# Kernel tuning notes

Hardware: AMD Instinct MI355X
Metric: run time of the kernel (lower is better)

The kernel has to match this reference:

```python
"""Hybrid diffusion / flow-matching trunk: one inference step serving two request groups with shared weights.

Layers (DEPTH = 4):
  even layers: one combined input projection -> bidirectional chunked GLA heads (4)
               || bidirectional chunkwise retention heads (4) -> concat -> one output projection
  odd layers : multi-head latent attention (8 heads, low-rank compressed KV, decoupled rotary key)
  every layer: squared-ReLU MLP; sandwich RMSNorm around each sub-layer; adaLN shift/scale/gate
               from SiLU(c) for latent tokens or SiLU(c_ctx) for context tokens.
Context tokens read only context tokens; latent tokens read all context + all latent tokens
(softmax: one softmax over [context keys, latent keys]; scans: latent scan starts from the
final context state of the same direction). Latent positions: 2-D axial rotary on the grid
(row = t // GRID_W, col = t % GRID_W); context carries no position.

Inputs: x_prompt (BATCH, SEQ, D_MODEL); x_sample (DEC_BATCH, DEC_SEQ, D_MODEL);
  cache_ckv (DEC_BATCH, N_ODD, PAST_LEN, KV_LORA); cache_kpe (DEC_BATCH, N_ODD, PAST_LEN, QK_ROPE);
  state_gla (DEC_BATCH, N_EVEN, 2, H_A, DK_A, DV_A); state_ret (DEC_BATCH, N_EVEN, 2, H_B, DK_B, DV_B);
  c (DEC_BATCH, D_MODEL); c_ctx (D_MODEL,); then the weights.
Returns (y_prompt, y_sample, new_ckv, new_kpe, new_state_gla, new_state_ret):
  y_prompt (BATCH, SEQ, D_MODEL), y_sample (DEC_BATCH, DEC_SEQ, D_MODEL),
  new_ckv (BATCH, N_ODD, SEQ, KV_LORA), new_kpe (BATCH, N_ODD, SEQ, QK_ROPE),
  new_state_gla (BATCH, N_EVEN, 2, H_A, DK_A, DV_A), new_state_ret (BATCH, N_EVEN, 2, H_B, DK_B, DV_B)
  (axis 2 of scan states: 0 = forward direction, 1 = backward direction).
"""
import jax, jax.numpy as jnp
from jax import lax
import numpy as np

D_MODEL = 1024
BATCH = 16
SEQ = 256
DEPTH = 4
DEC_BATCH = 8
DEC_SEQ = 2048
PAST_LEN = 256

GRID_W = 64
N_EVEN = (DEPTH + 1) // 2
N_ODD = DEPTH // 2
D_FF = 4 * D_MODEL
EPS = 1e-6
ROPE_BASE = 10000.0
CHUNK = 64
Q_BLOCK = 128
H_A = 4
DK_A = 64
DV_A = 128
GATE_RANK = 16
GATE_NORM = 16.0
H_B = 4
DK_B = 64
DV_B = 128
H_C = 8
Q_LORA = 256
KV_LORA = 256
QK_NOPE = 128
QK_ROPE = 64
V_HEAD_C = 128
A_QK = H_A * DK_A
A_V = H_A * DV_A
B_QK = H_B * DK_B
B_V = H_B * DV_B
EVEN_SPLITS = (A_QK, A_QK, A_V, A_V, 2 * GATE_RANK, B_QK, B_QK, B_V, B_V)
EVEN_IN = 2 * A_QK + 2 * A_V + 2 * GATE_RANK + 2 * B_QK + 2 * B_V
EVEN_OUT = A_V + B_V
ODD_SPLITS = (Q_LORA, KV_LORA, QK_ROPE)
ODD_IN = Q_LORA + KV_LORA + QK_ROPE


def rms_norm(x, g=None):
    xf = x.astype(jnp.float32)
    y = xf * lax.rsqrt(jnp.mean(jnp.square(xf), axis=-1, keepdims=True) + EPS)
    if g is not None:
        y = y * g.astype(jnp.float32)
    return y.astype(x.dtype)


def split_cols(x, sizes):
    return jnp.split(x, np.cumsum(sizes)[:-1].tolist(), axis=-1)


def ada_mod(cond, w_ada, b_ada):
    m = jnp.einsum('bd,de->be', jax.nn.silu(cond), w_ada) + b_ada
    return jnp.split(m[:, None, :], 6, axis=-1)


def pre_norm_mod(x, g, shift, scale):
    return rms_norm(x, g) * (1.0 + scale) + shift


def post_norm_residual(x, y, g, gate):
    return x + gate * rms_norm(y, g)


def sq_relu_mlp(h, w1, w2):
    u = jax.nn.relu(jnp.einsum('bld,df->blf', h, w1))
    return jnp.einsum('blf,fd->bld', jnp.square(u), w2)


def axial_rope(rows, rot_dim):
    row = jnp.repeat(jnp.arange(rows), GRID_W).astype(jnp.float32)
    col = jnp.tile(jnp.arange(GRID_W), rows).astype(jnp.float32)
    n_freq = rot_dim // 4
    inv = ROPE_BASE ** (-jnp.arange(n_freq, dtype=jnp.float32) / n_freq)
    ang = jnp.concatenate([row[:, None] * inv, col[:, None] * inv], axis=-1)
    return jnp.cos(ang), jnp.sin(ang)


def apply_rope(x, cos, sin):
    half = x.shape[-1] // 2
    xf = x.astype(jnp.float32)
    x1, x2 = xf[..., :half], xf[..., half:]
    c, s = cos[None, :, None, :], sin[None, :, None, :]
    return jnp.concatenate([x1 * c - x2 * s, x1 * s + x2 * c], axis=-1).astype(x.dtype)


def chunked_gated_scan(q, k, v, log_a, s0):
    '''S_t = diag(exp(log_a_t)) S_{t-1} + k_t^T v_t ; o_t = q_t S_t, in chunkwise form.
    q, k, log_a (B, L, H, dk); v (B, L, H, dv); s0 (B, H, dk, dv). Returns o (B, L, H, dv), S_final.'''
    nb, L, H, _ = q.shape
    dv = v.shape[-1]
    n = L // CHUNK

    def to_chunks(t):
        t = t.astype(jnp.float32).reshape(nb, n, CHUNK, H, t.shape[-1])
        return jnp.transpose(t, (1, 0, 3, 2, 4))

    qc, kc, vc, gc = to_chunks(q), to_chunks(k), to_chunks(v), to_chunks(log_a)
    causal_in_chunk = jnp.tril(jnp.ones((CHUNK, CHUNK), dtype=bool))

    def step(S, inp):
        qi, ki, vi, gi = inp
        b = jnp.cumsum(gi, axis=2)
        b_last = b[:, :, -1:, :]
        q_dec = qi * jnp.exp(b)
        k_inv = ki * jnp.exp(-b)
        a = jnp.where(causal_in_chunk, jnp.einsum('bhik,bhjk->bhij', q_dec, k_inv), 0.0)
        o = jnp.einsum('bhik,bhkv->bhiv', q_dec, S) + jnp.einsum('bhij,bhjv->bhiv', a, vi)
        k_up = ki * jnp.exp(b_last - b)
        S_new = jnp.exp(b_last[:, :, 0, :])[..., None] * S + jnp.einsum('bhjk,bhjv->bhkv', k_up, vi)
        return S_new, o

    S_fin, oc = lax.scan(step, s0.astype(jnp.float32), (qc, kc, vc, gc))
    o = jnp.transpose(oc, (1, 0, 3, 2, 4)).reshape(nb, L, H, dv)
    return o.astype(q.dtype), S_fin


def bidir_scan(q, k, v, log_a_fwd, log_a_bwd, s_fwd, s_bwd):
    flip = lambda t: jnp.flip(t, axis=1)
    o_f, S_f = chunked_gated_scan(q, k, v, log_a_fwd, s_fwd)
    o_b, S_b = chunked_gated_scan(flip(q), flip(k), flip(v), flip(log_a_bwd), s_bwd)
    return o_f + flip(o_b), S_f, S_b


def even_mixer(h, w_in, w_gk2, b_gk2, gla_norm, ret_decay, w_out, s_gla, s_ret, rope):
    '''GLA heads || retention heads. h (B, L, D); s_gla (B, 2, H_A, DK_A, DV_A); s_ret (B, 2, H_B, DK_B, DV_B).'''
    nb, L, _ = h.shape
    proj = jnp.einsum('bld,de->ble', h, w_in)
    qa, ka, va, ga, gk_lr, qb, kb, vb, gb = split_cols(proj, EVEN_SPLITS)
    qa = qa.reshape(nb, L, H_A, DK_A) * DK_A ** -0.5
    ka = ka.reshape(nb, L, H_A, DK_A)
    va = va.reshape(nb, L, H_A, DV_A)
    gate_pre = jnp.einsum('bldr,drk->bldk', gk_lr.reshape(nb, L, 2, GATE_RANK), w_gk2) + b_gk2
    log_a = (jax.nn.log_sigmoid(gate_pre.astype(jnp.float32)) / GATE_NORM).reshape(nb, L, 2, H_A, DK_A)
    o_a, sa_f, sa_b = bidir_scan(qa, ka, va, log_a[:, :, 0], log_a[:, :, 1], s_gla[:, 0], s_gla[:, 1])
    o_a = rms_norm(o_a, gla_norm).reshape(nb, L, A_V) * jax.nn.silu(ga)
    qb = qb.reshape(nb, L, H_B, DK_B)
    kb = kb.reshape(nb, L, H_B, DK_B) * DK_B ** -0.5
    vb = vb.reshape(nb, L, H_B, DV_B)
    if rope is not None:
        qb, kb = apply_rope(qb, *rope), apply_rope(kb, *rope)
    log_g = -jnp.exp(ret_decay.astype(jnp.float32))
    g_f = jnp.broadcast_to(log_g[0][:, None], (nb, L, H_B, DK_B))
    g_b = jnp.broadcast_to(log_g[1][:, None], (nb, L, H_B, DK_B))
    o_b, sb_f, sb_b = bidir_scan(qb, kb, vb, g_f, g_b, s_ret[:, 0], s_ret[:, 1])
    o_b = rms_norm(o_b).reshape(nb, L, B_V) * jax.nn.silu(gb)
    y = jnp.einsum('ble,ed->bld', jnp.concatenate([o_a, o_b], axis=-1), w_out)
    return y, jnp.stack([sa_f, sa_b], axis=1), jnp.stack([sb_f, sb_b], axis=1)


def blocked_attention(q, k, v):
    nb, Lq, H, dq = q.shape
    dv = v.shape[-1]
    scale = dq ** -0.5
    kf, vf = k.astype(jnp.float32), v.astype(jnp.float32)
    qblocks = jnp.moveaxis(q.reshape(nb, Lq // Q_BLOCK, Q_BLOCK, H, dq), 1, 0)

    def one_block(qi):
        s = jnp.einsum('bqhd,bkhd->bhqk', qi.astype(jnp.float32), kf) * scale
        p = jax.nn.softmax(s, axis=-1)
        return jnp.einsum('bhqk,bkhv->bqhv', p, vf).astype(q.dtype)

    out = lax.map(one_block, qblocks)
    return jnp.moveaxis(out, 0, 1).reshape(nb, Lq, H, dv)


def mla_expand(ckv, kpe, w_kv_b, rope):
    nb, L, _ = ckv.shape
    kv = jnp.einsum('blr,re->ble', ckv, w_kv_b).reshape(nb, L, H_C, QK_NOPE + V_HEAD_C)
    k_pe = kpe[:, :, None, :]
    if rope is not None:
        k_pe = apply_rope(k_pe, *rope)
    k = jnp.concatenate([kv[..., :QK_NOPE], jnp.broadcast_to(k_pe, (nb, L, H_C, QK_ROPE))], axis=-1)
    return k, kv[..., QK_NOPE:]


def mla_mixer(h, w_in, q_a_norm, w_q_b, kv_a_norm, w_kv_b, w_out, rope, ckv_ctx=None, kpe_ctx=None):
    nb, L, _ = h.shape
    q_lat, ckv, kpe = split_cols(jnp.einsum('bld,de->ble', h, w_in), ODD_SPLITS)
    q = jnp.einsum('blr,re->ble', rms_norm(q_lat, q_a_norm), w_q_b).reshape(nb, L, H_C, QK_NOPE + QK_ROPE)
    ckv = rms_norm(ckv, kv_a_norm)
    k, v = mla_expand(ckv, kpe, w_kv_b, rope)
    if rope is not None:
        q = jnp.concatenate([q[..., :QK_NOPE], apply_rope(q[..., QK_NOPE:], *rope)], axis=-1)
    if ckv_ctx is not None:
        k_c, v_c = mla_expand(ckv_ctx, kpe_ctx, w_kv_b, None)
        k = jnp.concatenate([k_c, k], axis=1)
        v = jnp.concatenate([v_c, v], axis=1)
    o = blocked_attention(q, k, v)
    y = jnp.einsum('ble,ed->bld', o.reshape(nb, L, H_C * V_HEAD_C), w_out)
    return y, ckv, kpe


def setup_inputs(seed: int = 0) -> dict:
    key = jax.random.key(seed)
    ks = iter(jax.random.split(key, 32))
    nrm = lambda shape, scale: jax.random.normal(next(ks), shape, jnp.float32) * scale
    gain = lambda shape: 1.0 + nrm(shape, 0.05)
    decay_init = jnp.log(-jnp.log1p(-(2.0 ** (-5.0 - jnp.arange(H_B, dtype=jnp.float32)))))
    return {
        'x_prompt': nrm((BATCH, SEQ, D_MODEL), 1.0),
        'x_sample': nrm((DEC_BATCH, DEC_SEQ, D_MODEL), 1.0),
        'cache_ckv': nrm((DEC_BATCH, N_ODD, PAST_LEN, KV_LORA), 1.0),
        'cache_kpe': nrm((DEC_BATCH, N_ODD, PAST_LEN, QK_ROPE), 1.0),
        'state_gla': nrm((DEC_BATCH, N_EVEN, 2, H_A, DK_A, DV_A), 1.0),
        'state_ret': nrm((DEC_BATCH, N_EVEN, 2, H_B, DK_B, DV_B), 1.0),
        'c': nrm((DEC_BATCH, D_MODEL), 1.0),
        'c_ctx': nrm((D_MODEL,), 1.0),
        'w_ada': nrm((DEPTH, D_MODEL, 6 * D_MODEL), 0.5 * D_MODEL ** -0.5),
        'b_ada': nrm((DEPTH, 6 * D_MODEL), 0.02),
        'norm_mix_pre': gain((DEPTH, D_MODEL)),
        'norm_mix_post': gain((DEPTH, D_MODEL)),
        'norm_mlp_pre': gain((DEPTH, D_MODEL)),
        'norm_mlp_post': gain((DEPTH, D_MODEL)),
        'w_in_even': nrm((N_EVEN, D_MODEL, EVEN_IN), D_MODEL ** -0.5),
        'w_gk2': nrm((N_EVEN, 2, GATE_RANK, A_QK), GATE_RANK ** -0.5),
        'b_gk2': nrm((N_EVEN, 2, A_QK), 0.1),
        'gla_norm': gain((N_EVEN, DV_A)),
        'ret_decay': decay_init + nrm((N_EVEN, 2, H_B), 0.05),
        'w_out_even': nrm((N_EVEN, EVEN_OUT, D_MODEL), EVEN_OUT ** -0.5),
        'w_in_odd': nrm((N_ODD, D_MODEL, ODD_IN), D_MODEL ** -0.5),
        'q_a_norm': gain((N_ODD, Q_LORA)),
        'w_q_b': nrm((N_ODD, Q_LORA, H_C * (QK_NOPE + QK_ROPE)), Q_LORA ** -0.5),
        'kv_a_norm': gain((N_ODD, KV_LORA)),
        'w_kv_b': nrm((N_ODD, KV_LORA, H_C * (QK_NOPE + V_HEAD_C)), KV_LORA ** -0.5),
        'w_out_odd': nrm((N_ODD, H_C * V_HEAD_C, D_MODEL), (H_C * V_HEAD_C) ** -0.5),
        'w_mlp1': nrm((DEPTH, D_MODEL, D_FF), D_MODEL ** -0.5),
        'w_mlp2': nrm((DEPTH, D_FF, D_MODEL), D_FF ** -0.5),
    }


def reference(x_prompt, x_sample, cache_ckv, cache_kpe, state_gla, state_ret, c, c_ctx,
              w_ada, b_ada, norm_mix_pre, norm_mix_post, norm_mlp_pre, norm_mlp_post,
              w_in_even, w_gk2, b_gk2, gla_norm, ret_decay, w_out_even,
              w_in_odd, q_a_norm, w_q_b, kv_a_norm, w_kv_b, w_out_odd,
              w_mlp1, w_mlp2):
    n_lat = x_sample.shape[1]
    rows = n_lat // GRID_W
    rope_ret = axial_rope(rows, DK_B)
    rope_mla = axial_rope(rows, QK_ROPE)
    nb_ctx = x_prompt.shape[0]
    zero_gla = jnp.zeros((nb_ctx, 2, H_A, DK_A, DV_A), jnp.float32)
    zero_ret = jnp.zeros((nb_ctx, 2, H_B, DK_B, DV_B), jnp.float32)

    xc, xl = x_prompt, x_sample
    new_ckv, new_kpe, new_gla, new_ret = [], [], [], []
    for l in range(DEPTH):
        i = l // 2
        sh1c, sc1c, gt1c, sh2c, sc2c, gt2c = ada_mod(c_ctx[None, :], w_ada[l], b_ada[l])
        sh1l, sc1l, gt1l, sh2l, sc2l, gt2l = ada_mod(c, w_ada[l], b_ada[l])
        hc = pre_norm_mod(xc, norm_mix_pre[l], sh1c, sc1c)
        hl = pre_norm_mod(xl, norm_mix_pre[l], sh1l, sc1l)
        if l % 2 == 0:
            ew = (w_in_even[i], w_gk2[i], b_gk2[i], gla_norm[i], ret_decay[i], w_out_even[i])
            yc, sg, sr = even_mixer(hc, *ew, zero_gla, zero_ret, None)
            yl, _, _ = even_mixer(hl, *ew, state_gla[:, i], state_ret[:, i], rope_ret)
            new_gla.append(sg)
            new_ret.append(sr)
        else:
            ow = (w_in_odd[i], q_a_norm[i], w_q_b[i], kv_a_norm[i], w_kv_b[i], w_out_odd[i])
            yc, ckv_c, kpe_c = mla_mixer(hc, *ow, None)
            yl, _, _ = mla_mixer(hl, *ow, rope_mla, cache_ckv[:, i], cache_kpe[:, i])
            new_ckv.append(ckv_c)
            new_kpe.append(kpe_c)
        xc = post_norm_residual(xc, yc, norm_mix_post[l], gt1c)
        xl = post_norm_residual(xl, yl, norm_mix_post[l], gt1l)
        hc = pre_norm_mod(xc, norm_mlp_pre[l], sh2c, sc2c)
        hl = pre_norm_mod(xl, norm_mlp_pre[l], sh2l, sc2l)
        xc = post_norm_residual(xc, sq_relu_mlp(hc, w_mlp1[l], w_mlp2[l]), norm_mlp_post[l], gt2c)
        xl = post_norm_residual(xl, sq_relu_mlp(hl, w_mlp1[l], w_mlp2[l]), norm_mlp_post[l], gt2l)

    return (xc, xl, jnp.stack(new_ckv, axis=1), jnp.stack(new_kpe, axis=1),
            jnp.stack(new_gla, axis=1), jnp.stack(new_ret, axis=1))
```

## Files before the change

kernel.hip:

```cpp
#include <hip/hip_runtime.h>
#include <hip/hip_bf16.h>
#include <cstdio>
#include <cstdint>
namespace pg8 {
#define PG8_LAS __attribute__((address_space(3)))
typedef unsigned short bf16_t;
typedef short bf16x8 __attribute__((ext_vector_type(8)));
typedef float f32x4 __attribute__((ext_vector_type(4)));
typedef unsigned u32x4 __attribute__((ext_vector_type(4)));
constexpr int BM = 256, BK = 64, HALF = 128, HTB = HALF * BK * 2  , STAGE_BYTES = 8 * HTB, NXCD = 8, WGM = 8;

__host__ __device__ __forceinline__ int lds_byte(int r, int c) { const int st = (r >> 4) * 2 + (c >> 5), rr = r & 15, cc = c & 31, ob = rr * 64 + cc * 2; return st * 1024 + (ob ^ (((ob >> 9) & 1) << 5)); }
__host__ __device__ __forceinline__ void stage_rc(int b, int& R, int& C) { const int st = b / 1024, sb = b % 1024, swz = sb ^ (((sb >> 9) & 1) << 5); R = (st >> 1) * 16 + swz / 64; C = (st & 1) * 32 + (swz % 64) / 2; }
__host__ __device__ __forceinline__ int perm32(int rho) { const int n = rho >> 4, i = rho & 15; return 8 * (i >> 2) + 4 * n + (i & 3); }

struct Unit { int pm, pn, ks, kt0, nt; };
struct Gemm { const bf16_t* A; const bf16_t* Bt; int M, N, K; };

struct StaticOrder {
    int nM, nN, nwg, G, c, ntk;
    __host__ __device__ void init(int M, int N, int G_, int c_, int K) { nM = M / BM; nN = N / BM; nwg = nM * nN; G = G_; c = c_; ntk = K / BK; }
    __host__ __device__ bool next(int i, Unit& u) const {
        const long L = (long)i * G + c; if (L >= nwg) return false;
        int wgid = (int)L; { const int q = nwg / NXCD, r = nwg % NXCD, xcd = wgid % NXCD, off = wgid / NXCD; wgid = (xcd < r ? xcd * (q + 1) : r * (q + 1) + (xcd - r) * q) + off; }
        const int nig = WGM * nN, gid = wgid / nig, fm = gid * WGM, gsz = (nM - fm) < WGM ? (nM - fm) : WGM;
        u.pm = fm + ((wgid % nig) % gsz); u.pn = (wgid % nig) / gsz; u.ks = -1; u.kt0 = 0; u.nt = ntk; return true;
    }
    __device__ __forceinline__ void a_ready(const Unit&) const {}
    __device__ __forceinline__ void done(const Unit&) const {}
};


struct TailSplitOrder {
    int c, ntk, mode;
    __device__ void init(int c_, int K, int mode_) { c = c_; ntk = K / BK; mode = mode_; }
    __device__ bool next(int i, Unit& u) const {
        const int xcd = c & 7, j = c >> 3;
        const int round = mode == 2 ? i + 1 : i;
        if (round == 0) { u.pm = xcd * 8 + (j & 7); u.pn = j >> 3; u.ks = -1; u.kt0 = 0; u.nt = ntk; return true; }
        if (round == 1 && mode != 1) { u.pm = 64 + xcd * 2 + (j & 1); u.pn = (j >> 1) & 3; u.ks = j >> 3; u.nt = ntk >> 2; u.kt0 = u.ks * u.nt; return true; }
        return false;
    }
    __device__ __forceinline__ void a_ready(const Unit&) const {}
    __device__ __forceinline__ void done(const Unit&) const {}
};

typedef float f32x2c_t __attribute__((ext_vector_type(2))); typedef __bf16 bf16x2c_t __attribute__((ext_vector_type(2)));
__device__ __forceinline__ unsigned cvt_pk_bf16(float lo, float hi) { f32x2c_t v = {lo, hi}; bf16x2c_t b = __builtin_convertvector(v, bf16x2c_t); return __builtin_bit_cast(unsigned, b); }

template <int ACT> struct EpiBf16 {
    static constexpr bool PERM = true, AFTER_DRAIN = false;
    bf16_t* O; int ldc;
    __device__ __forceinline__ void operator()(const f32x4 (&acc)[2][2][4][2], const Unit& u, int wr, int wc, int fr, int fq) const {
        const int row0 = u.pm * BM + wr * 64 + fr; const int col0 = u.pn * BM + wc * 32 + 8 * fq;
#if defined(HYB_EPI_REP)
        for (int rep_ = 0; rep_ < HYB_EPI_REP; ++rep_) { asm volatile("" ::: "memory");
#endif
#pragma unroll
        for (int ai = 0; ai < 2; ++ai)
#pragma unroll
            for (int m = 0; m < 4; ++m) { bf16_t* rowp = O + (size_t)(row0 + ai * HALF + m * 16) * ldc + col0;
#pragma unroll
                for (int bj = 0; bj < 2; ++bj) { f32x4 v0 = acc[ai][bj][m][0], v1 = acc[ai][bj][m][1];
                    if (ACT == 1) {
#pragma unroll
                        for (int j = 0; j < 4; ++j) { const float a = fmaxf(v0[j], 0.f), b = fmaxf(v1[j], 0.f); v0[j] = a * a; v1[j] = b * b; } }
                    u32x4 w; w.x = cvt_pk_bf16(v0[0], v0[1]); w.y = cvt_pk_bf16(v0[2], v0[3]); w.z = cvt_pk_bf16(v1[0], v1[1]); w.w = cvt_pk_bf16(v1[2], v1[3]);
#if defined(HYB_NT_STORE)
                    __builtin_nontemporal_store(w, (u32x4*)(rowp + bj * HALF)); } }
#else
                    *(u32x4*)(rowp + bj * HALF) = w; } }
#endif
#if defined(HYB_EPI_REP)
        }
#endif
    }
};
struct EpiYsplit {
    static constexpr bool PERM = true, AFTER_DRAIN = false;
    bf16_t* Y; bf16_t* SL;
    __device__ __forceinline__ void operator()(const f32x4 (&acc)[2][2][4][2], const Unit& u, int wr, int wc, int fr, int fq) const {
        const int row0 = u.pm * BM + wr * 64 + fr; const int col0 = u.pn * BM + wc * 32 + 8 * fq;
        if (u.ks < 0) {
#pragma unroll
            for (int ai = 0; ai < 2; ++ai)
#pragma unroll
                for (int m = 0; m < 4; ++m) { bf16_t* rowp = Y + (size_t)(row0 + ai * HALF + m * 16) * 1024 + col0;
#pragma unroll
                    for (int bj = 0; bj < 2; ++bj) { const f32x4 v0 = acc[ai][bj][m][0], v1 = acc[ai][bj][m][1];
                        u32x4 w; w.x = cvt_pk_bf16(v0[0], v0[1]); w.y = cvt_pk_bf16(v0[2], v0[3]); w.z = cvt_pk_bf16(v1[0], v1[1]); w.w = cvt_pk_bf16(v1[2], v1[3]);
                        *(u32x4*)(rowp + bj * HALF) = w; } }
        } else {
            bf16_t* base = SL + (size_t)u.ks * (4096 * 1024);
#pragma unroll
            for (int ai = 0; ai < 2; ++ai)
#pragma unroll
                for (int m = 0; m < 4; ++m) { bf16_t* rowp = base + (size_t)(row0 - 16384 + ai * HALF + m * 16) * 1024 + col0;
#pragma unroll
                    for (int bj = 0; bj < 2; ++bj) { const f32x4 v0 = acc[ai][bj][m][0], v1 = acc[ai][bj][m][1];
                        u32x4 w; w.x = cvt_pk_bf16(v0[0], v0[1]); w.y = cvt_pk_bf16(v0[2], v0[3]); w.z = cvt_pk_bf16(v1[0], v1[1]); w.w = cvt_pk_bf16(v1[2], v1[3]);
                        *(u32x4*)(rowp + bj * HALF) = w; } }
        }
    }
};
struct EpiOddIn {
    static constexpr bool PERM = false, AFTER_DRAIN = true;
    bf16_t* QN; bf16_t* ACKV; float* KPERAW; float* out_ckv; float* out_kpe; const float* gq; const float* gkv; int li;
    __device__ __forceinline__ void fused(f32x4 (&acc)[2][2][4][2], const Unit& u, int wr, int wc, int fr, int fq, PG8_LAS unsigned char* lds, int wid, int lane) const {
        PG8_LAS float* P = (PG8_LAS float*)lds;
        if (u.pn < 2) {
#pragma unroll
            for (int ai = 0; ai < 2; ++ai)
#pragma unroll
                for (int m = 0; m < 4; ++m) { float s = 0.f;
#pragma unroll
                    for (int bj = 0; bj < 2; ++bj)
#pragma unroll
                        for (int n = 0; n < 2; ++n) { const f32x4 x = acc[ai][bj][m][n]; s += (x[0] * x[0] + x[1] * x[1]) + (x[2] * x[2] + x[3] * x[3]); }
                    s += __shfl_xor(s, 16); s += __shfl_xor(s, 32);
                    if (fq == 0) P[(ai * HALF + wr * 64 + m * 16 + fr) * 4 + wc] = s; }
        }
        asm volatile("s_waitcnt lgkmcnt(0)" ::: "memory"); __builtin_amdgcn_s_barrier(); asm volatile("" ::: "memory");
        if (u.pn < 2) {
            const float* gv = u.pn == 0 ? gq : gkv;
#pragma unroll
            for (int ai = 0; ai < 2; ++ai)
#pragma unroll
                for (int m = 0; m < 4; ++m) { const int r = ai * HALF + wr * 64 + m * 16 + fr; const int grow = u.pm * BM + r;
                    const float tot = (P[r * 4 + 0] + P[r * 4 + 1]) + (P[r * 4 + 2] + P[r * 4 + 3]);
                    const float rstd = 1.0f / sqrtf(tot * (1.0f / 256.0f) + 1e-6f);
                    const int drow = grow < 4096 ? grow : 4096 + ((grow - 4096) >> 11) * 2304 + 256 + ((grow - 4096) & 2047);
#pragma unroll
                    for (int bj = 0; bj < 2; ++bj)
#pragma unroll
                        for (int n = 0; n < 2; ++n) { const int col = bj * HALF + wc * 32 + n * 16 + 4 * fq; const f32x4 g = *(const f32x4*)(gv + col);
                            const f32x4 v = acc[ai][bj][m][n] * rstd * g;
                            unsigned long long w = (unsigned long long)cvt_pk_bf16(v[0], v[1]) | ((unsigned long long)cvt_pk_bf16(v[2], v[3]) << 32);
                            if (u.pn == 0) *(unsigned long long*)(QN + (size_t)grow * 256 + col) = w;
                            else { *(unsigned long long*)(ACKV + (size_t)drow * 256 + col) = w;
                                   if (grow < 4096) *(f32x4*)(out_ckv + ((size_t)((grow >> 8) * 2 + li) * 256 + (grow & 255)) * 256 + col) = v; } } }
        } else if (wc < 2) {
#pragma unroll
            for (int ai = 0; ai < 2; ++ai)
#pragma unroll
                for (int m = 0; m < 4; ++m) { const int r = ai * HALF + wr * 64 + m * 16 + fr; const int grow = u.pm * BM + r;
#pragma unroll
                    for (int n = 0; n < 2; ++n) { const int col = wc * 32 + n * 16 + 4 * fq; const f32x4 v = acc[ai][0][m][n];
                        *(f32x4*)(KPERAW + (size_t)grow * 64 + col) = v;
                        if (grow < 4096) *(f32x4*)(out_kpe + ((size_t)((grow >> 8) * 2 + li) * 256 + (grow & 255)) * 64 + col) = v; } }
        }
    }
};

template <class Epi, class Sched, bool ALIGN_EPI = false, bool SP2 = false>
__device__ __forceinline__ void gemm_phase(PG8_LAS unsigned char* lds, const Gemm g, const Sched& S, const Epi& E, const int tid) {
    const int  wid = __builtin_amdgcn_readfirstlane(tid >> 6), lane = tid & 63, wr = wid >> 2, wc = wid & 3, fr = lane & 15, fq = lane >> 4;
    const int K = g.K;
    unsigned voffA[2], voffB[2];
#pragma unroll
    for (int i = 0; i < 2; ++i) { int R, C; stage_rc(tid * 16 + i * 8192, R, C); const int Rb = Epi::PERM ? ((R & ~31) + perm32(R & 31)) : R;
        voffA[i] = (unsigned)(R * K + C) * 2u; voffB[i] = (unsigned)(Rb * K + C) * 2u; }
    const size_t kstep = (size_t)(BK * 2);
    const size_t hstep = (size_t)HALF * K * 2;
    const size_t tstep = 2 * hstep;
    const unsigned ldsw = (unsigned)wid * 1024u;
    const int aoff = lds_byte(wr * 64 + fr, fq * 8), boff = lds_byte(wc * 32 + fr, fq * 8);
#define PG8_SA(b, h) (((b) * 2 + (h)) * HTB)
#define PG8_SB(b, h) ((4 + (b) * 2 + (h)) * HTB)
#define PG8_STAGE(bufoff, gbase, voff) do { _Pragma("unroll") for (int _i = 0; _i < 2; ++_i) \
        __builtin_amdgcn_global_load_lds((const unsigned*)((const char*)(gbase) + (voff)[_i]), (PG8_LAS unsigned*)(lds + (bufoff) + ldsw + _i * 8192), 16, 0, 0); } while (0)
#define PG8_LDA(dst, b, h) do { _Pragma("unroll") for (int m = 0; m < 4; ++m) _Pragma("unroll") for (int k = 0; k < 2; ++k) dst[m][k] = *(const PG8_LAS bf16x8*)(lds + PG8_SA(b, h) + aoff + m * 2048 + k * 1024); } while (0)
#define PG8_LDB(dst, b, h) do { _Pragma("unroll") for (int n = 0; n < 2; ++n) _Pragma("unroll") for (int k = 0; k < 2; ++k) dst[n][k] = *(const PG8_LAS bf16x8*)(lds + PG8_SB(b, h) + boff + n * 2048 + k * 1024); } while (0)
#define PG8_MMA(ai, bj, At, Bt) do { __builtin_amdgcn_s_setprio(1); _Pragma("unroll") for (int m = 0; m < 4; ++m) _Pragma("unroll") for (int n = 0; n < 2; ++n) _Pragma("unroll") for (int k = 0; k < 2; ++k) \
        acc[ai][bj][m][n] = __builtin_amdgcn_mfma_f32_16x16x32_bf16(Bt[n][k], At[m][k], acc[ai][bj][m][n], 0, 0, 0); __builtin_amdgcn_s_setprio(0); } while (0)
#define PG8_WAIT_V(n) asm volatile("s_waitcnt vmcnt(" #n ")" ::: "memory")
#define PG8_WAIT_L(n) asm volatile("s_waitcnt lgkmcnt(" #n ")" ::: "memory")
#define PG8_BAR __builtin_amdgcn_s_barrier()
#define PG8_SCHED __builtin_amdgcn_sched_barrier(0)
    Unit cur, nxt; int ui = 0;
    if (!S.next(0, cur)) return;
    f32x4 acc[2][2][4][2];
#pragma unroll
    for (int a = 0; a < 2; ++a)
#pragma unroll
        for (int b = 0; b < 2; ++b)
#pragma unroll
            for (int m = 0; m < 4; ++m)
#pragma unroll
                for (int n = 0; n < 2; ++n) acc[a][b][m][n] = (f32x4){0.f, 0.f, 0.f, 0.f};
    bf16x8 At[4][2], B0[2][2], B1[2][2];
    const char* cA = (const char*)g.A + (size_t)cur.pm * tstep + (size_t)cur.kt0 * kstep; const char* cB = (const char*)g.Bt + (size_t)cur.pn * tstep + (size_t)cur.kt0 * kstep;
    S.a_ready(cur);
    if constexpr (SP2) {
        PG8_STAGE(PG8_SB(0, 0), cB, voffB); PG8_STAGE(PG8_SB(0, 1), cB + hstep, voffB); PG8_STAGE(PG8_SA(0, 0), cA, voffA); PG8_STAGE(PG8_SA(0, 1), cA + hstep, voffA);
        if (wr == 1) PG8_BAR;
        PG8_WAIT_V(2); PG8_BAR;
        PG8_STAGE(PG8_SB(1, 0), cB + kstep, voffB); PG8_STAGE(PG8_SA(1, 0), cA + kstep, voffA); PG8_STAGE(PG8_SB(1, 1), cB + hstep + kstep, voffB);
        PG8_WAIT_V(6); PG8_BAR;
    } else {
        PG8_STAGE(PG8_SB(0, 0), cB, voffB); PG8_STAGE(PG8_SA(0, 0), cA, voffA); PG8_STAGE(PG8_SB(0, 1), cB + hstep, voffB); PG8_STAGE(PG8_SA(0, 1), cA + hstep, voffA);
        if (wr == 1) PG8_BAR;
        PG8_WAIT_V(4); PG8_BAR;
        PG8_STAGE(PG8_SB(1, 0), cB + kstep, voffB); PG8_STAGE(PG8_SA(1, 0), cA + kstep, voffA); PG8_STAGE(PG8_SB(1, 1), cB + hstep + kstep, voffB);
        PG8_WAIT_V(6); PG8_BAR;
    }
    for (;;) {
        const bool has_next = S.next(ui + 1, nxt);
        const char* nA = has_next ? (const char*)g.A + (size_t)nxt.pm * tstep + (size_t)nxt.kt0 * kstep : cA; const char* nB = has_next ? (const char*)g.Bt + (size_t)nxt.pn * tstep + (size_t)nxt.kt0 * kstep : cB;
        const int nt = cur.nt;
        for (int t = 0; t < nt; t += 2) {
            const bool last = (t == nt - 2);
            const char* a1 = cA + (size_t)(t + 1) * kstep;
            const char* a2 = last ? nA : cA + (size_t)(t + 2) * kstep; const char* b2 = last ? nB : cB + (size_t)(t + 2) * kstep;
            const char* a3 = a2 + kstep; const char* b3 = b2 + kstep;
            if (last && has_next) S.a_ready(nxt);
            if constexpr (SP2) {
            PG8_LDB(B0, 0, 0); PG8_LDB(B1, 0, 1); PG8_SCHED; PG8_LDA(At, 0, 0); PG8_STAGE(PG8_SA(1, 1), a1 + hstep, voffA);
            PG8_WAIT_V(8); PG8_WAIT_L(0); PG8_BAR; PG8_MMA(0, 0, At, B0); PG8_MMA(0, 1, At, B1); PG8_BAR; PG8_SCHED;
            PG8_LDA(At, 0, 1); PG8_STAGE(PG8_SB(0, 0), b2, voffB); PG8_STAGE(PG8_SB(0, 1), b2 + hstep, voffB); PG8_STAGE(PG8_SA(0, 0), a2, voffA);
            PG8_WAIT_V(8); PG8_WAIT_L(0); PG8_BAR; PG8_MMA(1, 0, At, B0); PG8_MMA(1, 1, At, B1); PG8_BAR; PG8_SCHED;
            PG8_LDB(B0, 1, 0); PG8_LDB(B1, 1, 1); PG8_SCHED; PG8_LDA(At, 1, 0); PG8_STAGE(PG8_SA(0, 1), a2 + hstep, voffA);
            PG8_WAIT_V(8); PG8_WAIT_L(0); PG8_BAR; PG8_MMA(0, 0, At, B0); PG8_MMA(0, 1, At, B1); PG8_BAR; PG8_SCHED;
            PG8_LDA(At, 1, 1); PG8_STAGE(PG8_SB(1, 0), b3, voffB); PG8_STAGE(PG8_SB(1, 1), b3 + hstep, voffB); PG8_STAGE(PG8_SA(1, 0), a3, voffA);
            PG8_WAIT_V(8); PG8_WAIT_L(0); PG8_BAR; PG8_MMA(1, 0, At, B0); PG8_MMA(1, 1, At, B1); PG8_BAR; PG8_SCHED;
            } else {
            PG8_LDB(B0, 0, 0); PG8_SCHED; PG8_LDA(At, 0, 0); PG8_STAGE(PG8_SA(1, 1), a1 + hstep, voffA);
            PG8_WAIT_L(8); PG8_BAR; PG8_WAIT_L(0); PG8_MMA(0, 0, At, B0); PG8_BAR; PG8_SCHED;
            PG8_LDB(B1, 0, 1); PG8_STAGE(PG8_SB(0, 0), b2, voffB);
            PG8_BAR; PG8_WAIT_L(0); PG8_MMA(0, 1, At, B1); PG8_BAR;
            PG8_LDA(At, 0, 1); PG8_STAGE(PG8_SA(0, 0), a2, voffA);
            PG8_BAR; PG8_WAIT_L(0); PG8_MMA(1, 0, At, B0); PG8_BAR; PG8_SCHED;
            PG8_STAGE(PG8_SB(0, 1), b2 + hstep, voffB);
            PG8_WAIT_V(6); PG8_BAR; PG8_MMA(1, 1, At, B1); PG8_BAR;
            PG8_LDB(B0, 1, 0); PG8_SCHED; PG8_LDA(At, 1, 0); PG8_STAGE(PG8_SA(0, 1), a2 + hstep, voffA);
            PG8_WAIT_L(8); PG8_BAR; PG8_WAIT_L(0); PG8_MMA(0, 0, At, B0); PG8_BAR; PG8_SCHED;
            PG8_LDB(B1, 1, 1); PG8_STAGE(PG8_SB(1, 0), b3, voffB);
            PG8_BAR; PG8_WAIT_L(0); PG8_MMA(0, 1, At, B1); PG8_BAR;
            PG8_LDA(At, 1, 1); PG8_STAGE(PG8_SA(1, 0), a3, voffA);
            PG8_BAR; PG8_WAIT_L(0); PG8_MMA(1, 0, At, B0); PG8_BAR; PG8_SCHED;
            PG8_STAGE(PG8_SB(1, 1), b3 + hstep, voffB);
            PG8_WAIT_V(6); PG8_BAR; PG8_MMA(1, 1, At, B1); PG8_BAR;
            }
        }
        if constexpr (ALIGN_EPI) { if (wr == 0) PG8_BAR; }
        if constexpr (!Epi::AFTER_DRAIN) { E(acc, cur, wr, wc, fr, fq); S.done(cur); }
        if (!has_next) break;
#pragma unroll
        for (int a = 0; a < 2; ++a)
#pragma unroll
            for (int b = 0; b < 2; ++b)
#pragma unroll
                for (int m = 0; m < 4; ++m)
#pragma unroll
                    for (int n = 0; n < 2; ++n) acc[a][b][m][n] = (f32x4){0.f, 0.f, 0.f, 0.f};
        cur = nxt; cA = nA; cB = nB; ++ui;
        if constexpr (ALIGN_EPI) { if (wr == 1) PG8_BAR; }
    }
    PG8_WAIT_V(0);
    if constexpr (!ALIGN_EPI) { if (wr == 0) PG8_BAR; }
    PG8_BAR;
    if constexpr (Epi::AFTER_DRAIN) { E.fused(acc, cur, wr, wc, fr, fq, lds, wid, lane); S.done(cur); }
#undef PG8_SA
#undef PG8_SB
#undef PG8_STAGE
#undef PG8_LDA
#undef PG8_LDB
#undef PG8_MMA
#undef PG8_WAIT_V
#undef PG8_WAIT_L
#undef PG8_BAR
#undef PG8_SCHED
}
}

constexpr int NWAVES = 8;
constexpr int D = 1024, FF = 4096, M_CTX = 4096, M_LAT = 16384, M = M_CTX + M_LAT;
constexpr int L_LAT = 2048, L_CTX = 256, PAST = 256, LKV = PAST + L_LAT;
constexpr int MKV = M_CTX + 8 * LKV;
constexpr int EVEN_N = 3104, EVEN_NP = 3328, ODD_N = 576, ODD_NP = 768;
constexpr float EPS = 1e-6f;
constexpr int PC_QA = 0, PC_KA = 256, PC_VA = 512, PC_GA = 1024, PC_QB = 1536, PC_KB = 1792, PC_VB = 2048, PC_GB = 2560, PC_GK = 3072;
constexpr size_t OUT_Y = 0, OUT_CKV = 20971520, OUT_KPE = 23068672, OUT_SGLA = 23592960, OUT_SRET = 25690112;

constexpr size_t MiB = 1u << 20;
constexpr size_t WS_CTL = 0, CTL_ZERO_BYTES = 64 * 1024;
constexpr size_t WS_MOD = 1 * MiB;
constexpr size_t WS_ROPE = 2 * MiB;
constexpr size_t WS_KPE = 3 * MiB;
constexpr size_t WS_ACKV = 6 * MiB;
constexpr size_t WS_WINE = 18 * MiB;
constexpr size_t WS_WOUTE = 31 * MiB;
constexpr size_t WS_WINO = 35 * MiB;
constexpr size_t WS_WQB = 38 * MiB;
constexpr size_t WS_WKVB = 40 * MiB;
constexpr size_t WS_WOUTO = 42 * MiB;
constexpr size_t WS_W1 = 46 * MiB;
constexpr size_t WS_W2 = 78 * MiB;
constexpr size_t WS_HB = 110 * MiB;
constexpr size_t WS_Y = 150 * MiB;
constexpr size_t WS_BIG = 190 * MiB;
constexpr size_t WS_Q = WS_BIG, WS_KV = WS_BIG + 60 * MiB, WS_QN = WS_BIG + 148 * MiB;
constexpr size_t WS_SLAB = 350 * MiB;
constexpr size_t WS_END = 382 * MiB;

constexpr int RING_BYTES = 131072;
constexpr int LDS_MISC = 155648;
constexpr int LDS_BYTES = 163840;

#define GAS __attribute__((address_space(1)))
#define LAS __attribute__((address_space(3)))
typedef unsigned short bf16;
typedef unsigned v4u __attribute__((ext_vector_type(4)));
typedef unsigned v2u __attribute__((ext_vector_type(2)));
typedef float f32x4 __attribute__((ext_vector_type(4)));
typedef float f32x16 __attribute__((ext_vector_type(16)));
typedef short bf16x8 __attribute__((ext_vector_type(8)));
typedef short s16x4 __attribute__((ext_vector_type(4)));
#define LDS_WAIT() asm volatile("s_waitcnt lgkmcnt(0)" ::: "memory")
#define VM_WAIT() asm volatile("s_waitcnt vmcnt(0)" ::: "memory")
typedef float f32x2_t __attribute__((ext_vector_type(2))); typedef __bf16 bf16x2_t __attribute__((ext_vector_type(2)));
__device__ __forceinline__ unsigned pk2(float lo, float hi) { f32x2_t v = {lo, hi}; bf16x2_t b = __builtin_convertvector(v, bf16x2_t); return __builtin_bit_cast(unsigned, b); }
__device__ __forceinline__ unsigned f2bf(float f) { return pk2(f, f) & 0xffffu; }
__device__ __forceinline__ float bflo(unsigned w) { return __builtin_bit_cast(float, w << 16); }
__device__ __forceinline__ float bfhi(unsigned w) { return __builtin_bit_cast(float, w & 0xffff0000u); }
__device__ __forceinline__ float wave_sum(float v) {
#pragma unroll
    for (int o = 1; o < 64; o <<= 1) v += __shfl_xor(v, o);
    return v;
}
__device__ __forceinline__ float siluf(float x) { return x * __builtin_amdgcn_rcpf(1.0f + __expf(-x)); }

#define XB_TMO      128
#define XB_XCNT(j)  (256  + 64 * (j))
#define XB_XSUB(j)  (1280 + 64 * (j))
#define XB_XGEN(j)  (2304 + 64 * (j))
#define XB_TOP      3328
#define XB_TOPGEN   3392
#define XCD_BAR_WORDS 3456
#define XB_SPIN_CAP (1u << 20)
__device__ __forceinline__ unsigned xb_ld(unsigned* p)              { return __hip_atomic_load(p, __ATOMIC_RELAXED, __HIP_MEMORY_SCOPE_AGENT); }
__device__ __forceinline__ unsigned xb_add(unsigned* p, unsigned v) { return __hip_atomic_fetch_add(p, v, __ATOMIC_RELAXED, __HIP_MEMORY_SCOPE_AGENT); }
__device__ __forceinline__ unsigned xb_xcc_id() { return (unsigned)__builtin_amdgcn_s_getreg((3 << 11) | 20) & 0xFu; }
#define XB_SPIN(cond, bar) do { unsigned _sp = 0; while (cond) { __builtin_amdgcn_s_sleep(1); \
    if ((++_sp & 255u) == 0u) { if (xb_ld(&(bar)[XB_TMO])) break; if (_sp > XB_SPIN_CAP) { atomicAdd(&(bar)[XB_TMO], 1u); break; } } } } while (0)
struct XcdBarrier { unsigned* bar; unsigned x; volatile LAS unsigned* st; };
__device__ __forceinline__ XcdBarrier xcd_barrier_post(unsigned* bar, volatile LAS unsigned* st) {
    XcdBarrier b; b.bar = bar; b.x = xb_xcc_id(); b.st = st;
    if (threadIdx.x == 0) (void)xb_add(&bar[XB_XCNT(b.x)], 1u);
    return b;
}
__device__ __forceinline__ void xcd_barrier_complete(unsigned* bar, unsigned x, unsigned& nloc, unsigned& nx) {
    const unsigned G = gridDim.x * gridDim.y * gridDim.z;
    unsigned sum, cnt, mine, sp = 0u;
    for (;;) {
        sum = 0u; cnt = 0u; mine = 0u;
#pragma unroll
        for (unsigned j = 0; j < 16; ++j) { const unsigned c = xb_ld(&bar[XB_XCNT(j)]); sum += c; cnt += (c > 0u) ? 1u : 0u; mine = (j == x) ? c : mine; }
        if (sum == G) break;
        __builtin_amdgcn_s_sleep(1);
        if ((++sp & 255u) == 0u) { if (xb_ld(&bar[XB_TMO])) break; if (sp > XB_SPIN_CAP) { atomicAdd(&bar[XB_TMO], 1u); break; } }
    }
    nloc = mine > 0u ? mine : 1u; nx = cnt > 0u ? cnt : 1u;
}
__device__ __forceinline__ void xcd_barrier(const XcdBarrier& b) {
    asm volatile("s_waitcnt vmcnt(0)" ::: "memory");
    __syncthreads();
    if (threadIdx.x == 0) {
        unsigned* bar = b.bar;
        __builtin_amdgcn_s_waitcnt(0);
        unsigned nloc = b.st[0], nx = b.st[1];
        if (nloc == 0u) { xcd_barrier_complete(bar, b.x, nloc, nx); b.st[0] = nloc; b.st[1] = nx; }
        const unsigned old = xb_add(&bar[XB_XSUB(b.x)], 1u);
        const unsigned gen = old / nloc;
        if (old + 1u == (gen + 1u) * nloc) {
            __builtin_amdgcn_fence(__ATOMIC_RELEASE, "agent");
            asm volatile("s_waitcnt vmcnt(0)" ::: "memory");
            const unsigned og = xb_add(&bar[XB_TOP], 1u);
            const unsigned tg = og / nx;
            if (og + 1u == (tg + 1u) * nx) xb_add(&bar[XB_TOPGEN], 1u);
            else XB_SPIN(xb_ld(&bar[XB_TOPGEN]) == tg, bar);
            __builtin_amdgcn_fence(__ATOMIC_ACQUIRE, "agent");
            xb_add(&bar[XB_XGEN(b.x)], 1u);
            asm volatile("s_waitcnt vmcnt(0)" ::: "memory");
        } else {
            XB_SPIN(xb_ld(&bar[XB_XGEN(b.x)]) == gen, bar);
            __builtin_amdgcn_fence(__ATOMIC_ACQUIRE, "agent");
            asm volatile("s_waitcnt vmcnt(0)" ::: "memory");
        }
    }
    __syncthreads();
}

struct Params { const float* in[28]; float* out; unsigned char* ws; int ph_lo, ph_hi, use_bar, pad; };
enum { I_XP = 0, I_XS, I_CCKV, I_CKPE, I_SGLA, I_SRET, I_C, I_CCTX, I_WADA, I_BADA, I_NMIXPRE, I_NMIXPOST, I_NMLPPRE, I_NMLPPOST,
       I_WINE, I_WGK2, I_BGK2, I_GLAN, I_RDEC, I_WOUTE, I_WINO, I_QAN, I_WQB, I_KVAN, I_WKVB, I_WOUTO, I_W1, I_W2 };
struct Frame { LAS unsigned char* lds; int tid, lane, wave, vcu, G, bid; };
constexpr int LDS_PT = LDS_MISC + 256;
__device__ __forceinline__ const void* ldp(LAS unsigned char* lds, int i) {
    const volatile LAS unsigned* p = (const volatile LAS unsigned*)(lds + LDS_PT) + 2 * i;
    const unsigned lo = __builtin_amdgcn_readfirstlane(p[0]), hi = __builtin_amdgcn_readfirstlane(p[1]);
    return (const void*)(const GAS void*)(((unsigned long long)hi << 32) | lo);
}
#define PIN(i) ((const float*)ldp(F.lds, (i)))
#define POUT ((float*)ldp(F.lds, 28))
#define PWS ((unsigned char*)ldp(F.lds, 29))

__device__ __forceinline__ void p0_transpose_item(const float* W, int K, int N, bf16* WT, int kb, int n0, int dn0, LAS float* scr, int lane) {
    const int k0 = 64 * kb;
#pragma unroll 8
    for (int i = 0; i < 32; ++i) { const int kk = 2 * i + (lane >> 5); scr[kk * 33 + (lane & 31)] = W[(size_t)(k0 + kk) * N + n0 + (lane & 31)]; }
    LDS_WAIT(); asm volatile("" ::: "memory");
    const int c = lane & 7;
#pragma unroll
    for (int j = 0; j < 4; ++j) { const int n = (lane >> 3) + 8 * j; const LAS float* s = scr + (8 * c) * 33 + n;
        v4u o; o.x = pk2(s[0 * 33], s[1 * 33]); o.y = pk2(s[2 * 33], s[3 * 33]); o.z = pk2(s[4 * 33], s[5 * 33]); o.w = pk2(s[6 * 33], s[7 * 33]);
        *(GAS v4u*)(WT + (size_t)(dn0 + n) * K + k0 + 8 * c) = o; }
    LDS_WAIT(); asm volatile("" ::: "memory");
}
__device__ __forceinline__ int even_col_map(int n0) { return n0 < 1536 ? n0 : (n0 < 1568 ? 3072 + (n0 - 1536) : n0 - 32); }

__device__ __forceinline__ void setup_work(Frame& F, const Params& P, int wgi, int nwg, int lmask, int emask, int omask) {
    unsigned char* ws = PWS;
    LAS float* scr = (LAS float*)(F.lds + F.wave * 16384);
    __syncthreads();
    {
        LAS float* S = (LAS float*)(F.lds);
        LAS float* R = (LAS float*)(F.lds + 40960);
        { const float* cp_ = PIN(I_C); const float* cc_ = PIN(I_CCTX);
          for (int i = F.tid; i < 9 * 1024; i += 512) { const int n = i >> 10, d = i & 1023; const float cv = n < 8 ? cp_[n * 1024 + d] : cc_[d]; S[i] = siluf(cv); } }
        const float* wada_ = PIN(I_WADA); const float* bada_ = PIN(I_BADA);
        __syncthreads();
        const int nl = __builtin_popcount(lmask);
        for (int uu = wgi; uu < nl * 64; uu += nwg) {
            int li_ = uu >> 6, l = 0; { int m_ = lmask; for (int k_ = 0; k_ < 4; ++k_) { if (m_ & 1) { if (li_ == 0) { l = k_; break; } --li_; } m_ >>= 1; } }
            const int cb = (uu & 63) * 96;
            if (F.tid < 384) {
                const int c4 = (F.tid % 24) * 4, part = F.tid / 24;
                const float* Wp = wada_ + ((size_t)l * 1024 + part * 64) * 6144 + cb + c4;
                f32x4 a[9];
#pragma unroll
                for (int n = 0; n < 9; ++n) a[n] = (f32x4){0.f, 0.f, 0.f, 0.f};
#pragma unroll 4
                for (int d = 0; d < 64; ++d) { const f32x4 w = *(const f32x4*)(Wp + (size_t)d * 6144);
#pragma unroll
                    for (int n = 0; n < 9; ++n) a[n] += w * S[n * 1024 + part * 64 + d]; }
#pragma unroll
                for (int n = 0; n < 9; ++n) *(LAS f32x4*)(R + (part * 9 + n) * 96 + c4) = a[n];
            }
            __syncthreads();
            for (int i = F.tid; i < 9 * 96; i += 512) { const int n = i / 96, c = i % 96; float s = 0.f;
#pragma unroll
                for (int p = 0; p < 16; ++p) s += R[(p * 9 + n) * 96 + c];
                ((float*)(ws + WS_MOD))[((size_t)l * 9 + n) * 6144 + cb + c] = s + bada_[l * 6144 + cb + c]; }
            __syncthreads();
        }
    }
    {
        const int wk = wgi * NWAVES + F.wave, NW = nwg * NWAVES; int base = 0;
#define SEG(sel, count, ...) do { if (sel) { for (int q = (wk + NW - base % NW) % NW; q < (count); q += NW) { __VA_ARGS__; } base += (count); } } while (0)
        const int I_E = (1024 / 64) * (EVEN_N / 32), I_OE = 16 * 32, I_O = 16 * (ODD_N / 32), I_QB = 4 * 48, I_KVB = 4 * 64, I_M1 = 16 * 128, I_M2 = 64 * 32;
#pragma unroll
        for (int l = 0; l < 2; ++l) {
            SEG((emask >> l) & 1, I_E, { const int nb = EVEN_N / 32, kb = q / nb, n0 = (q % nb) * 32;
                p0_transpose_item(PIN(I_WINE) + (size_t)l * 1024 * EVEN_N, 1024, EVEN_N, (bf16*)(ws + WS_WINE) + (size_t)l * EVEN_NP * 1024, kb, n0, even_col_map(n0), scr, F.lane); });
            SEG((emask >> l) & 1, I_OE, { const int kb = q / 32, n0 = (q % 32) * 32;
                p0_transpose_item(PIN(I_WOUTE) + (size_t)l * 1024 * 1024, 1024, 1024, (bf16*)(ws + WS_WOUTE) + (size_t)l * 1024 * 1024, kb, n0, n0, scr, F.lane); });
            SEG((omask >> l) & 1, I_O, { const int nb = ODD_N / 32, kb = q / nb, n0 = (q % nb) * 32;
                p0_transpose_item(PIN(I_WINO) + (size_t)l * 1024 * ODD_N, 1024, ODD_N, (bf16*)(ws + WS_WINO) + (size_t)l * ODD_NP * 1024, kb, n0, n0, scr, F.lane); });
            SEG((omask >> l) & 1, I_QB, { const int kb = q / 48, n0 = (q % 48) * 32;
                p0_transpose_item(PIN(I_WQB) + (size_t)l * 256 * 1536, 256, 1536, (bf16*)(ws + WS_WQB) + (size_t)l * 1536 * 256, kb, n0, n0, scr, F.lane); });
            SEG((omask >> l) & 1, I_KVB, { const int kb = q / 64, n0 = (q % 64) * 32;
                p0_transpose_item(PIN(I_WKVB) + (size_t)l * 256 * 2048, 256, 2048, (bf16*)(ws + WS_WKVB) + (size_t)l * 2048 * 256, kb, n0, n0, scr, F.lane); });
            SEG((omask >> l) & 1, I_OE, { const int kb = q / 32, n0 = (q % 32) * 32;
                p0_transpose_item(PIN(I_WOUTO) + (size_t)l * 1024 * 1024, 1024, 1024, (bf16*)(ws + WS_WOUTO) + (size_t)l * 1024 * 1024, kb, n0, n0, scr, F.lane); });
        }
#pragma unroll
        for (int l = 0; l < 4; ++l) {
            SEG((lmask >> l) & 1, I_M1, { const int kb = q / 128, n0 = (q % 128) * 32;
                p0_transpose_item(PIN(I_W1) + (size_t)l * 1024 * 4096, 1024, 4096, (bf16*)(ws + WS_W1) + (size_t)l * 4096 * 1024, kb, n0, n0, scr, F.lane); });
            SEG((lmask >> l) & 1, I_M2, { const int kb = q / 32, n0 = (q % 32) * 32;
                p0_transpose_item(PIN(I_W2) + (size_t)l * 4096 * 1024, 4096, 1024, (bf16*)(ws + WS_W2) + (size_t)l * 1024 * 4096, kb, n0, n0, scr, F.lane); });
        }
#undef SEG
    }
    const int gt = wgi * 512 + F.tid, NGT = nwg * 512;
#pragma unroll
    for (int l = 0; l < 2; ++l) {
        if ((emask >> l) & 1) for (int i = gt; i < 224 * 128; i += NGT) *(GAS v4u*)((bf16*)(ws + WS_WINE) + ((size_t)l * EVEN_NP + EVEN_N) * 1024 + (size_t)i * 8) = (v4u){0u, 0u, 0u, 0u};
        if ((omask >> l) & 1) for (int i = gt; i < 192 * 128; i += NGT) *(GAS v4u*)((bf16*)(ws + WS_WINO) + ((size_t)l * ODD_NP + ODD_N) * 1024 + (size_t)i * 8) = (v4u){0u, 0u, 0u, 0u};
    }
}
__device__ __forceinline__ void p0_prologue(Frame& F, const Params& P) {
    unsigned char* ws = PWS;
    setup_work(F, P, F.vcu, F.G, 0x5, 0x3, 0x0);
    const int gt = F.vcu * 512 + F.tid, NGT = F.G * 512;
    for (int i = gt; i < 2048 * 32; i += NGT) { const int t = i >> 5, j = i & 31; const float inv = powf(10000.0f, -(float)(j & 15) / 16.0f);
        const float ang = (float)(j < 16 ? (t >> 6) : (t & 63)) * inv;
        ((float*)(ws + WS_ROPE))[i] = cosf(ang); ((float*)(ws + WS_ROPE))[65536 + i] = sinf(ang); }
}

__device__ __forceinline__ void row_y(f32x4 (&yv)[4], const bf16* Y, const bf16* SL, int row, int l4) {
    if (row < 16384) {
#pragma unroll
        for (int j = 0; j < 4; ++j) { const v2u yw = *(const v2u*)(Y + (size_t)row * D + l4 + 256 * j); yv[j] = (f32x4){bflo(yw.x), bfhi(yw.x), bflo(yw.y), bfhi(yw.y)}; }
    } else {
        const bf16* sp = SL + (size_t)(row - 16384) * D + l4;
#pragma unroll
        for (int j = 0; j < 4; ++j) { const v2u w0 = *(const v2u*)(sp + 256 * j), w1 = *(const v2u*)(sp + 4194304 + 256 * j), w2 = *(const v2u*)(sp + 2 * 4194304 + 256 * j), w3 = *(const v2u*)(sp + 3 * 4194304 + 256 * j);
            yv[j] = ((f32x4){bflo(w0.x), bfhi(w0.x), bflo(w0.y), bfhi(w0.y)} + (f32x4){bflo(w1.x), bfhi(w1.x), bflo(w1.y), bfhi(w1.y)}) +
                    ((f32x4){bflo(w2.x), bfhi(w2.x), bflo(w2.y), bfhi(w2.y)} + (f32x4){bflo(w3.x), bfhi(w3.x), bflo(w3.y), bfhi(w3.y)}); }
    }
}
struct RowVec { f32x4 gp[4], gt[4], gq[4], sc[4], sh[4]; };
__device__ __forceinline__ void row_post(f32x4 (&v)[4], const f32x4 (&yv)[4], const RowVec& R) {
    float s = 0.f;
#pragma unroll
    for (int j = 0; j < 4; ++j) s += (yv[j][0] * yv[j][0] + yv[j][1] * yv[j][1]) + (yv[j][2] * yv[j][2] + yv[j][3] * yv[j][3]);
    const float rstd = __builtin_amdgcn_rsqf(wave_sum(s) * (1.0f / 1024.0f) + EPS);
#pragma unroll
    for (int j = 0; j < 4; ++j) v[j] = v[j] + R.gt[j] * ((yv[j] * rstd) * R.gp[j]);
}
__device__ __forceinline__ void row_pass(Frame& F, const float* xa, const float* xb, bool xin_f32, bf16* XB, const bf16* Y, const bf16* SL, const float* g_post, const float* gate,
                                         const float* g_pre, const float* scale, const float* shift, bf16* H, bool has_post, bool has_pre) {
    const int gw = F.vcu * NWAVES + F.wave, NGW = F.G * NWAVES, l4 = F.lane * 4;
    RowVec R; int ncur = -1;
#pragma unroll
    for (int j = 0; j < 4; ++j) { R.gp[j] = has_post ? *(const f32x4*)(g_post + l4 + 256 * j) : (f32x4){0.f, 0.f, 0.f, 0.f}; R.gq[j] = has_pre ? *(const f32x4*)(g_pre + l4 + 256 * j) : (f32x4){0.f, 0.f, 0.f, 0.f};
        R.gt[j] = R.gp[j]; R.sc[j] = R.gp[j]; R.sh[j] = R.gp[j]; }
    for (int blk = gw; blk * 10 < M; blk += NGW) for (int i = 0; i < 10; i += 2) {
        const int row0 = blk * 10 + i; if (row0 >= M) break;
        const int n = row0 < M_CTX ? 8 : ((row0 - M_CTX) >> 11);
        if (n != ncur) { ncur = n;
#pragma unroll
            for (int j = 0; j < 4; ++j) { const int c = l4 + 256 * j;
                if (has_post) R.gt[j] = *(const f32x4*)(gate + (size_t)n * 6144 + c);
                if (has_pre) { R.sc[j] = *(const f32x4*)(scale + (size_t)n * 6144 + c); R.sh[j] = *(const f32x4*)(shift + (size_t)n * 6144 + c); } } }
        f32x4 v[2][4], yv[2][4];
#pragma unroll
        for (int q = 0; q < 2; ++q) { const int row = row0 + q;
            if (xin_f32) { const float* xr = row < M_CTX ? xa + (size_t)row * D : xb + (size_t)(row - M_CTX) * D;
#pragma unroll
                for (int j = 0; j < 4; ++j) v[q][j] = *(const f32x4*)(xr + l4 + 256 * j);
            } else {
#pragma unroll
                for (int j = 0; j < 4; ++j) { const v2u xw = *(const v2u*)(XB + (size_t)row * D + l4 + 256 * j); v[q][j] = (f32x4){bflo(xw.x), bfhi(xw.x), bflo(xw.y), bfhi(xw.y)}; }
            }
            if (has_post) row_y(yv[q], Y, SL, row, l4); }
#pragma unroll
        for (int q = 0; q < 2; ++q) { const int row = row0 + q;
            if (has_post) {
                row_post(v[q], yv[q], R);
#pragma unroll
                for (int j = 0; j < 4; ++j) *(v2u*)(XB + (size_t)row * D + l4 + 256 * j) = (v2u){pk2(v[q][j][0], v[q][j][1]), pk2(v[q][j][2], v[q][j][3])};
            }
            if (has_pre) {
                float s = 0.f;
#pragma unroll
                for (int j = 0; j < 4; ++j) s += (v[q][j][0] * v[q][j][0] + v[q][j][1] * v[q][j][1]) + (v[q][j][2] * v[q][j][2] + v[q][j][3] * v[q][j][3]);
                const float rstd = __builtin_amdgcn_rsqf(wave_sum(s) * (1.0f / 1024.0f) + EPS);
#pragma unroll
                for (int j = 0; j < 4; ++j) { const f32x4 h = ((v[q][j] * rstd) * R.gq[j]) * (1.0f + R.sc[j]) + R.sh[j];
                    *(v2u*)(H + (size_t)row * D + l4 + 256 * j) = (v2u){pk2(h[0], h[1]), pk2(h[2], h[3])}; }
            } }
    }
}
__device__ __forceinline__ void row_pass_final(Frame& F, const XcdBarrier& bar, const bf16* XB, float* OUT, const bf16* Y, const bf16* SL, const float* g_post, const float* gate) {
    const int gw = F.vcu * NWAVES + F.wave, l4 = F.lane * 4;
    v2u xw[10][4];
#pragma unroll
    for (int i = 0; i < 10; ++i) { const int row = gw * 10 + i;
        if (row < M) {
#pragma unroll
            for (int j = 0; j < 4; ++j) xw[i][j] = *(const v2u*)(XB + (size_t)row * D + l4 + 256 * j);
        } }
    xcd_barrier(bar);
    RowVec R; int ncur = -1;
#pragma unroll
    for (int j = 0; j < 4; ++j) { R.gp[j] = *(const f32x4*)(g_post + l4 + 256 * j); R.gt[j] = R.gp[j]; }
#pragma unroll
    for (int i = 0; i < 10; ++i) { const int row = gw * 10 + i;
        if (row < M) {
            const int n = row < M_CTX ? 8 : ((row - M_CTX) >> 11);
            if (n != ncur) { ncur = n;
#pragma unroll
                for (int j = 0; j < 4; ++j) R.gt[j] = *(const f32x4*)(gate + (size_t)n * 6144 + l4 + 256 * j); }
            f32x4 v[4], yv[4];
#pragma unroll
            for (int j = 0; j < 4; ++j) v[j] = (f32x4){bflo(xw[i][j].x), bfhi(xw[i][j].x), bflo(xw[i][j].y), bfhi(xw[i][j].y)};
            row_y(yv, Y, SL, row, l4); row_post(v, yv, R);
#pragma unroll
            for (int j = 0; j < 4; ++j) *(f32x4*)(OUT + (size_t)row * D + l4 + 256 * j) = v[j];
        } }
}

__device__ __forceinline__ int crow(int r, int hi) { return (r & 3) + 8 * (r >> 2) + 4 * hi; }
__device__ __forceinline__ unsigned cvtpk(float lo, float hi) { return pk2(lo, hi); }
#define SBAR() __builtin_amdgcn_sched_barrier(0)
__device__ __forceinline__ int vst_row(int k, int NB) { const int kk = (k & ~0xC) | ((k & 4) << 1) | ((k & 8) >> 1); return (kk >> 3) * NB * 512 + (kk & 7) * 64; }
__device__ __forceinline__ int vst(int k, int c, int NB) { return vst_row(k, NB) + (c >> 5) * 512 + (c & 31) * 2; }
__device__ __forceinline__ int v_rd_base(int lane) { return ((lane & 3) << 3) | (((lane >> 2) & 3) << 6) | (((lane >> 4) & 1) << 5) | (((lane >> 5) & 1) << 8); }
template <int OFF> __device__ __forceinline__ s16x4 tr_read(unsigned vb) { s16x4 r; asm volatile("ds_read_b64_tr_b16 %0, %1 offset:%2" : "=&v"(r) : "v"(vb), "i"(OFF) : "memory"); return r; }
#define PKF(L, H) ((bf16x8){L[0], L[1], L[2], L[3], H[0], H[1], H[2], H[3]})
#define PK4(P, BASE, OUT) do { unsigned a0_ = cvtpk(P[BASE + 0], P[BASE + 1]), a1_ = cvtpk(P[BASE + 2], P[BASE + 3]);   \
    unsigned b0_ = cvtpk(P[BASE + 4], P[BASE + 5]), b1_ = cvtpk(P[BASE + 6], P[BASE + 7]);                              \
    auto r0_ = __builtin_amdgcn_permlane32_swap(a0_, b0_, false, false); auto r1_ = __builtin_amdgcn_permlane32_swap(a1_, b1_, false, false); \
    v4u w_ = {r0_[0], r1_[0], r0_[1], r1_[1]}; OUT = __builtin_bit_cast(bf16x8, w_); } while (0)
__device__ __forceinline__ float fexp(float x) { return __builtin_amdgcn_exp2f(x * 1.4426950408889634f); }
__device__ __forceinline__ float logsig(float x) { return fminf(x, 0.f) - 0.6931471805599453f * __builtin_amdgcn_logf(1.0f + __builtin_amdgcn_exp2f(-1.4426950408889634f * fabsf(x))); }

constexpr int SC_QD = 0, SC_KI = 8192, SC_VT = 16384, SC_ST = 32768, SC_BT = 49152, SC_GK = 65536, SC_TOT = 69632, SC_DL = 71680, SC_W2 = 71936;
__device__ __forceinline__ void scan_phase(Frame& F, const Params& P, int li) {
    unsigned char* ws = PWS;
    const bf16* PROJ = (const bf16*)(ws + WS_BIG);
    const float* ROPE = (const float*)(ws + WS_ROPE);
    LAS unsigned char* G = F.lds;
    const unsigned gaddr = (unsigned)(uintptr_t)G;
    const int ri = F.wave >> 2, dq = F.wave & 3;
    for (int u0 = F.bid; u0 < 256; u0 += F.G) for (int kk_ = 0; kk_ < (u0 < 128 ? 1 : 2); ++kk_) {
        __syncthreads();
        const bool lat = u0 < 128; const int u = lat ? u0 : 2 * (u0 - 128) + kk_;
        const int sb = u >> 4, hh = (u >> 1) & 7, dir = u & 1;
        const int L = lat ? L_LAT : L_CTX, row0 = lat ? M_CTX + sb * L_LAT : sb * L_CTX, NC = L / 64;
        const bool gla = hh < 4; const int h = hh & 3;
        const int qc = (gla ? PC_QA : PC_QB) + h * 64, kc = (gla ? PC_KA : PC_KB) + h * 64, vc = (gla ? PC_VA : PC_VB) + h * 128, gkc = PC_GK + dir * 16;
        bf16* OUT = (bf16*)(ws + (dir == 0 ? WS_Y : WS_HB));
        const float* rdec_p = PIN(I_RDEC); const float* wgk2_p = PIN(I_WGK2); const float* bgk2_p = PIN(I_BGK2);
        const float lgr = gla ? 0.f : -fexp(rdec_p[(li * 2 + dir) * 4 + h]);
        f32x16 sacc; v4u w2f = {0u, 0u, 0u, 0u}; float gbias = 0.f;
        { int t0_ = F.tid; asm volatile("" : "+v"(t0_)); const int lane = t0_ & 63, r32 = lane & 31, hi = lane >> 5;
          if (gla && F.wave < 4) { const int kcol = h * 64 + 32 * (F.wave & 1) + r32; const float* wp_ = wgk2_p + ((size_t)(li * 2 + dir) * 16 + 8 * hi) * 256 + kcol;
              w2f = (v4u){pk2(wp_[0], wp_[256]), pk2(wp_[512], wp_[768]), pk2(wp_[1024], wp_[1280]), pk2(wp_[1536], wp_[1792])};
              gbias = bgk2_p[(li * 2 + dir) * 256 + kcol]; }
          if (!gla && t0_ < 64) ((LAS float*)(G + SC_DL))[t0_] = fexp(64.0f * lgr);
          const float* S0 = (gla ? PIN(I_SGLA) : PIN(I_SRET)) + ((size_t)((sb * 2 + li) * 2 + dir) * 4 + h) * 8192;
          if (lat) {
#pragma unroll
              for (int r = 0; r < 16; ++r) sacc[r] = S0[(32 * ri + crow(r, hi)) * 128 + 32 * dq + r32];
          } else sacc = f32x16{};
#pragma unroll
          for (int r = 0; r < 16; r += 2) { const unsigned w = pk2(sacc[r], sacc[r + 1]);
              LAS unsigned char* sp_ = G + SC_ST + (hi + 4 * ri) * 2048 + dq * 512 + r32 * 2 + ((r >> 3) & 1) * 4096 + ((r & 3) + 4 * ((r >> 2) & 1)) * 64;
              *(LAS unsigned short*)sp_ = (unsigned short)w; *(LAS unsigned short*)(sp_ + 64) = (unsigned short)(w >> 16); } }
        v2u pq0, pq1, pk0, pk1; v4u pv0, pv1; v4u pga = {0u, 0u, 0u, 0u};
#define SC_TOK(s, i) (dir == 0 ? 64 * (s) + (i) : L - 1 - (64 * (s) + (i)))
#define SC_LOAD(s) do { const unsigned ro_ = (unsigned)(row0 + SC_TOK(s, sti)) * (unsigned)(EVEN_NP * 2); const char* pc_ = (const char*)PROJ; \
        pq0 = *(const v2u*)(pc_ + (ro_ + (unsigned)(qc + 4 * c4) * 2u)); pq1 = *(const v2u*)(pc_ + (ro_ + (unsigned)(qc + 32 + 4 * c4) * 2u)); \
        pk0 = *(const v2u*)(pc_ + (ro_ + (unsigned)(kc + 4 * c4) * 2u)); pk1 = *(const v2u*)(pc_ + (ro_ + (unsigned)(kc + 32 + 4 * c4) * 2u)); \
        pv0 = *(const v4u*)(pc_ + (ro_ + (unsigned)(vc + 16 * c4) * 2u)); pv1 = *(const v4u*)(pc_ + (ro_ + (unsigned)(vc + 16 * c4 + 8) * 2u)); \
        if (gla && F.wave < 4) pga = *(const v4u*)(pc_ + ((unsigned)(row0 + SC_TOK(s, 32 * (F.wave >> 1) + (lane & 31))) * (unsigned)(EVEN_NP * 2) + (unsigned)(gkc + 8 * (lane >> 5)) * 2u)); } while (0)
        { int t0_ = F.tid; asm volatile("" : "+v"(t0_)); const int sti = t0_ >> 3, c4 = t0_ & 7, lane = t0_ & 63; SC_LOAD(0); }
        for (int s = 0; s < NC; ++s) {
            int tid_o = F.tid; asm volatile("" : "+v"(tid_o));
            const int lane = tid_o & 63, r32 = lane & 31, hi = lane >> 5, sti = tid_o >> 3, c4 = tid_o & 7;
            const int tok = SC_TOK(s, sti);
            if (gla) {
                __syncthreads();
                float cs[16]; float tsum = 0.f; const int th = F.wave >> 1, kq = 32 * (F.wave & 1) + r32;
                if (F.wave < 4) {
                    f32x16 gp;
#pragma unroll
                    for (int r = 0; r < 16; ++r) gp[r] = gbias;
                    gp = __builtin_amdgcn_mfma_f32_32x32x16_bf16(__builtin_bit_cast(bf16x8, pga), __builtin_bit_cast(bf16x8, w2f), gp, 0, 0, 0);
                    float g4[4], o4[4];
#pragma unroll
                    for (int j = 0; j < 4; ++j) { float run = 0.f;
#pragma unroll
                        for (int e = 0; e < 4; ++e) { run += logsig(gp[4 * j + e]) * (1.0f / 16.0f); cs[4 * j + e] = run; }
                        g4[j] = run; }
#pragma unroll
                    for (int j = 0; j < 4; ++j) o4[j] = __shfl_xor(g4[j], 32);
                    float acc_ = 0.f;
#pragma unroll
                    for (int j = 0; j < 4; ++j) { const float off = acc_ + (hi ? o4[j] : 0.f);
#pragma unroll
                        for (int e = 0; e < 4; ++e) cs[4 * j + e] += off;
                        acc_ += g4[j] + o4[j]; }
                    tsum = acc_;
                    if (hi == 0) ((LAS float*)(G + SC_TOT))[th * 64 + kq] = tsum;
                }
                LDS_WAIT(); __syncthreads();
                if (F.wave < 4) {
                    const float t0v = ((LAS float*)(G + SC_TOT))[kq]; const float pre = th ? t0v : 0.f;
#pragma unroll
                    for (int r = 0; r < 16; ++r) ((LAS float*)(G + SC_BT))[(32 * th + crow(r, hi)) * 64 + kq] = pre + cs[r];
                    if (th == 1 && hi == 0) ((LAS float*)(G + SC_DL))[kq] = fexp(pre + tsum);
                }
                LDS_WAIT(); __syncthreads();
            } else { __syncthreads(); }
            {
                float q[8], kk[8];
                q[0] = bflo(pq0.x); q[1] = bfhi(pq0.x); q[2] = bflo(pq0.y); q[3] = bfhi(pq0.y); q[4] = bflo(pq1.x); q[5] = bfhi(pq1.x); q[6] = bflo(pq1.y); q[7] = bfhi(pq1.y);
                kk[0] = bflo(pk0.x); kk[1] = bfhi(pk0.x); kk[2] = bflo(pk0.y); kk[3] = bfhi(pk0.y); kk[4] = bflo(pk1.x); kk[5] = bfhi(pk1.x); kk[6] = bflo(pk1.y); kk[7] = bfhi(pk1.y);
                if (gla) {
                    const f32x4 x0 = *(const LAS f32x4*)((LAS float*)(G + SC_BT) + sti * 64 + 4 * c4), x1 = *(const LAS f32x4*)((LAS float*)(G + SC_BT) + sti * 64 + 32 + 4 * c4);
#pragma unroll
                    for (int e = 0; e < 4; ++e) { const float e0 = fexp(x0[e]), e1 = fexp(x1[e]);
                        q[e] *= 0.125f * e0; kk[e] *= __builtin_amdgcn_rcpf(e0); q[4 + e] *= 0.125f * e1; kk[4 + e] *= __builtin_amdgcn_rcpf(e1); }
                } else {
                    if (lat) {
                        const float* cp = ROPE + (size_t)tok * 32 + 4 * c4; const f32x4 cv = *(const f32x4*)cp, sv = *(const f32x4*)(cp + 65536);
#pragma unroll
                        for (int e = 0; e < 4; ++e) { const float c = cv[e], sn = sv[e];
                            const float q1 = q[e], q2 = q[4 + e]; q[e] = q1 * c - q2 * sn; q[4 + e] = q1 * sn + q2 * c;
                            const float k1 = kk[e], k2 = kk[4 + e]; kk[e] = k1 * c - k2 * sn; kk[4 + e] = k1 * sn + k2 * c; }
                    }
                    const float bb = (float)(sti + 1) * lgr, eb = fexp(bb), ek = 0.125f * __builtin_amdgcn_rcpf(eb);
#pragma unroll
                    for (int e = 0; e < 8; ++e) { q[e] *= eb; kk[e] *= ek; }
                }
                *(LAS v2u*)(G + SC_QD + vst(sti, 4 * c4, 2)) = (v2u){pk2(q[0], q[1]), pk2(q[2], q[3])};
                *(LAS v2u*)(G + SC_QD + vst(sti, 32 + 4 * c4, 2)) = (v2u){pk2(q[4], q[5]), pk2(q[6], q[7])};
                *(LAS v2u*)(G + SC_KI + vst(sti, 4 * c4, 2)) = (v2u){pk2(kk[0], kk[1]), pk2(kk[2], kk[3])};
                *(LAS v2u*)(G + SC_KI + vst(sti, 32 + 4 * c4, 2)) = (v2u){pk2(kk[4], kk[5]), pk2(kk[6], kk[7])};
                *(LAS v4u*)(G + SC_VT + vst(sti, 16 * c4, 4)) = pv0; *(LAS v4u*)(G + SC_VT + vst(sti, 16 * c4 + 8, 4)) = pv1;
            }
            LDS_WAIT(); __syncthreads();
            if (s + 1 < NC) SC_LOAD(s + 1);
            bf16x8 qf[4]; bf16x8 pa0, pa1, pa2, pa3;
            { const int qb_ = vst_row(32 * ri + r32, 2) + 16 * hi;
              qf[0] = *(const LAS bf16x8*)(G + SC_QD + qb_); qf[1] = *(const LAS bf16x8*)(G + SC_QD + qb_ + 32); qf[2] = *(const LAS bf16x8*)(G + SC_QD + qb_ + 512); qf[3] = *(const LAS bf16x8*)(G + SC_QD + qb_ + 544); }
            { f32x16 p0 = {}, p1 = {};
              const int kb0 = vst_row(r32, 2) + 16 * hi, kb1 = vst_row(32 + r32, 2) + 16 * hi;
              { const bf16x8 a0 = *(const LAS bf16x8*)(G + SC_KI + kb0), a1 = *(const LAS bf16x8*)(G + SC_KI + kb0 + 32), a2 = *(const LAS bf16x8*)(G + SC_KI + kb0 + 512), a3 = *(const LAS bf16x8*)(G + SC_KI + kb0 + 544);
                p0 = __builtin_amdgcn_mfma_f32_32x32x16_bf16(a0, qf[0], p0, 0, 0, 0); p0 = __builtin_amdgcn_mfma_f32_32x32x16_bf16(a1, qf[1], p0, 0, 0, 0);
                p0 = __builtin_amdgcn_mfma_f32_32x32x16_bf16(a2, qf[2], p0, 0, 0, 0); p0 = __builtin_amdgcn_mfma_f32_32x32x16_bf16(a3, qf[3], p0, 0, 0, 0); }
              if (ri == 1) {
                  const bf16x8 c0 = *(const LAS bf16x8*)(G + SC_KI + kb1), c1 = *(const LAS bf16x8*)(G + SC_KI + kb1 + 32), c2 = *(const LAS bf16x8*)(G + SC_KI + kb1 + 512), c3 = *(const LAS bf16x8*)(G + SC_KI + kb1 + 544);
                  p1 = __builtin_amdgcn_mfma_f32_32x32x16_bf16(c0, qf[0], p1, 0, 0, 0); p1 = __builtin_amdgcn_mfma_f32_32x32x16_bf16(c1, qf[1], p1, 0, 0, 0);
                  p1 = __builtin_amdgcn_mfma_f32_32x32x16_bf16(c2, qf[2], p1, 0, 0, 0); p1 = __builtin_amdgcn_mfma_f32_32x32x16_bf16(c3, qf[3], p1, 0, 0, 0); }
#pragma unroll
              for (int r = 0; r < 16; ++r) { const bool keep = crow(r, hi) <= r32; if (ri == 0) { p0[r] = keep ? p0[r] : 0.f; } else { p1[r] = keep ? p1[r] : 0.f; } }
              PK4(p0, 0, pa0); PK4(p0, 8, pa1); PK4(p1, 0, pa2); PK4(p1, 8, pa3); }
            const unsigned vb = gaddr + SC_VT + v_rd_base(lane) + dq * 512, sbv = gaddr + SC_ST + v_rd_base(lane) + dq * 512;
#define SC_FR4(dst, base) do { const s16x4 l0_ = tr_read<0>(base), h0_ = tr_read<2048>(base), l1_ = tr_read<4096>(base), h1_ = tr_read<4096 + 2048>(base); \
              const s16x4 l2_ = tr_read<8192>(base), h2_ = tr_read<8192 + 2048>(base), l3_ = tr_read<12288>(base), h3_ = tr_read<12288 + 2048>(base); \
              asm volatile("s_waitcnt lgkmcnt(0)" ::: "memory"); SBAR(); \
              dst[0] = PKF(l0_, h0_); dst[1] = PKF(l1_, h1_); dst[2] = PKF(l2_, h2_); dst[3] = PKF(l3_, h3_); } while (0)
            bf16x8 vf_[4];
            { bf16x8 sf_[4]; SC_FR4(vf_, vb); SC_FR4(sf_, sbv); f32x16 o_ = {};
              o_ = __builtin_amdgcn_mfma_f32_32x32x16_bf16(pa0, vf_[0], o_, 0, 0, 0); o_ = __builtin_amdgcn_mfma_f32_32x32x16_bf16(pa1, vf_[1], o_, 0, 0, 0);
              if (ri == 1) { o_ = __builtin_amdgcn_mfma_f32_32x32x16_bf16(pa2, vf_[2], o_, 0, 0, 0); o_ = __builtin_amdgcn_mfma_f32_32x32x16_bf16(pa3, vf_[3], o_, 0, 0, 0); }
              o_ = __builtin_amdgcn_mfma_f32_32x32x16_bf16(qf[0], sf_[0], o_, 0, 0, 0); o_ = __builtin_amdgcn_mfma_f32_32x32x16_bf16(qf[1], sf_[1], o_, 0, 0, 0);
              o_ = __builtin_amdgcn_mfma_f32_32x32x16_bf16(qf[2], sf_[2], o_, 0, 0, 0); o_ = __builtin_amdgcn_mfma_f32_32x32x16_bf16(qf[3], sf_[3], o_, 0, 0, 0);
              char* dst_ = (char*)OUT;
#pragma unroll
              for (int r = 0; r < 16; r += 2) { const int i_ = 32 * ri + crow(r, hi); const int t_ = SC_TOK(s, i_); const unsigned w_ = pk2(o_[r], o_[r + 1]);
                  const unsigned a_ = (unsigned)(row0 + t_) * (unsigned)(D * 2) + (unsigned)(hh * 128 + 32 * dq + r32) * 2u;
                  *(bf16*)(dst_ + a_) = (bf16)w_; *(bf16*)(dst_ + (dir == 0 ? a_ + (unsigned)(D * 2) : a_ - (unsigned)(D * 2))) = (bf16)(w_ >> 16); } }
            __syncthreads();
            { const unsigned kt = gaddr + SC_KI + v_rd_base(lane) + ri * 512;
              bf16x8 kf[4];
              { const s16x4 l0_ = tr_read<0>(kt), h0_ = tr_read<1024>(kt), l1_ = tr_read<2048>(kt), h1_ = tr_read<2048 + 1024>(kt), l2_ = tr_read<4096>(kt), h2_ = tr_read<4096 + 1024>(kt), l3_ = tr_read<6144>(kt), h3_ = tr_read<6144 + 1024>(kt);
                asm volatile("s_waitcnt lgkmcnt(0)" ::: "memory"); SBAR();
                kf[0] = PKF(l0_, h0_); kf[1] = PKF(l1_, h1_); kf[2] = PKF(l2_, h2_); kf[3] = PKF(l3_, h3_); }
#pragma unroll
              for (int ks = 0; ks < 4; ++ks) sacc = __builtin_amdgcn_mfma_f32_32x32x16_bf16(kf[ks], vf_[ks], sacc, 0, 0, 0);
              const int stb_ = (hi + 4 * ri) * 2048 + dq * 512 + r32 * 2;
#pragma unroll
              for (int r = 0; r < 16; r += 2) { const int dk = 32 * ri + crow(r, hi); const float dl0 = ((LAS float*)(G + SC_DL))[dk], dl1 = ((LAS float*)(G + SC_DL))[dk + 1];
                  sacc[r] *= dl0; sacc[r + 1] *= dl1; const unsigned w_ = pk2(sacc[r], sacc[r + 1]);
                  LAS unsigned char* sp_ = G + SC_ST + stb_ + ((r >> 3) & 1) * 4096 + ((r & 3) + 4 * ((r >> 2) & 1)) * 64;
                  *(LAS unsigned short*)sp_ = (unsigned short)w_; *(LAS unsigned short*)(sp_ + 64) = (unsigned short)(w_ >> 16); } }
        }
        if (!lat) { int l2 = F.lane; asm volatile("" : "+v"(l2)); const int r32 = l2 & 31, hi = l2 >> 5; float* SO = POUT + (gla ? OUT_SGLA : OUT_SRET) + ((size_t)((sb * 2 + li) * 2 + dir) * 4 + h) * 8192;
#pragma unroll
            for (int r = 0; r < 16; ++r) SO[(32 * ri + crow(r, hi)) * 128 + 32 * dq + r32] = sacc[r]; }
    }
#undef SC_TOK
#undef SC_LOAD
#undef SC_FR4
    if (F.G == 256 && F.bid >= 128) { if (li == 0) setup_work(F, P, F.bid - 128, 128, 0x2, 0x0, 0x1); else setup_work(F, P, F.bid - 128, 128, 0x8, 0x0, 0x2); }
    else if (F.G != 256) { if (li == 0) setup_work(F, P, F.bid, F.G, 0x2, 0x0, 0x1); else setup_work(F, P, F.bid, F.G, 0x8, 0x0, 0x2); }
}
__device__ __forceinline__ void scan_combine(Frame& F, const Params& P, int li) {
    unsigned char* ws = PWS;
    const char* PROJ = (const char*)(ws + WS_BIG); const char* OF = (const char*)(ws + WS_Y); char* OB = (char*)(ws + WS_HB);
    const int gw = F.vcu * NWAVES + F.wave, NGW = F.G * NWAVES, lane = F.lane, hh = lane >> 3, dv = (lane & 7) * 16;
    f32x4 gn[4];
    { const float* gp_ = PIN(I_GLAN) + li * 128 + dv;
#pragma unroll
      for (int j = 0; j < 4; ++j) gn[j] = hh < 4 ? *(const f32x4*)(gp_ + 4 * j) : (f32x4){1.f, 1.f, 1.f, 1.f}; }
    const unsigned gcol = (unsigned)((hh < 4 ? PC_GA : PC_GB) + (hh & 3) * 128 + dv) * 2u, ocol = (unsigned)(hh * 128 + dv) * 2u;
    for (int row = gw; row < M; row += 2 * NGW) {
        v4u a[2][2], b[2][2], g[2][2];
#pragma unroll
        for (int i = 0; i < 2; ++i) { const int r_ = row + i * NGW; if (r_ < M) {
            const unsigned off = (unsigned)r_ * (unsigned)(D * 2) + ocol, goff = (unsigned)r_ * (unsigned)(EVEN_NP * 2) + gcol;
            a[i][0] = *(const v4u*)(OF + off); a[i][1] = *(const v4u*)(OF + off + 16); b[i][0] = *(const v4u*)(OB + off); b[i][1] = *(const v4u*)(OB + off + 16);
            g[i][0] = *(const v4u*)(PROJ + goff); g[i][1] = *(const v4u*)(PROJ + goff + 16); } }
#pragma unroll
        for (int i = 0; i < 2; ++i) { const int r_ = row + i * NGW; if (r_ < M) {
            const unsigned off = (unsigned)r_ * (unsigned)(D * 2) + ocol;
            float x[16], gg[16];
#pragma unroll
            for (int hf = 0; hf < 2; ++hf)
#pragma unroll
                for (int e = 0; e < 4; ++e) { x[8 * hf + 2 * e] = bflo(a[i][hf][e]) + bflo(b[i][hf][e]); x[8 * hf + 2 * e + 1] = bfhi(a[i][hf][e]) + bfhi(b[i][hf][e]);
                    gg[8 * hf + 2 * e] = bflo(g[i][hf][e]); gg[8 * hf + 2 * e + 1] = bfhi(g[i][hf][e]); }
            float ss = 0.f;
#pragma unroll
            for (int e = 0; e < 16; ++e) ss += x[e] * x[e];
            ss += __shfl_xor(ss, 1); ss += __shfl_xor(ss, 2); ss += __shfl_xor(ss, 4);
            const float rstd = __builtin_amdgcn_rsqf(ss * (1.0f / 128.0f) + EPS);
#pragma unroll
            for (int e = 0; e < 16; ++e) x[e] = x[e] * rstd * gn[e >> 2][e & 3] * siluf(gg[e]);
            *(v4u*)(OB + off) = (v4u){pk2(x[0], x[1]), pk2(x[2], x[3]), pk2(x[4], x[5]), pk2(x[6], x[7])};
            *(v4u*)(OB + off + 16) = (v4u){pk2(x[8], x[9]), pk2(x[10], x[11]), pk2(x[12], x[13]), pk2(x[14], x[15])}; } }
    }
}

__device__ __forceinline__ void cache_pass(Frame& F, const Params& P, int li) {
    unsigned char* ws = PWS;
    const int gt = F.vcu * 512 + F.tid, NGT = F.G * 512;
    const float* cckv_ = PIN(I_CCKV); const float* ckpe_ = PIN(I_CKPE);
    for (int i = gt; i < 8 * 256 * 32; i += NGT) { const int c8 = i & 31, t = (i >> 5) & 255, b = i >> 13;
        const float* s = cckv_ + ((size_t)((b * 2 + li) * 256 + t) * 32 + c8) * 8; const f32x4 a = *(const f32x4*)s, c = *(const f32x4*)(s + 4);
        *(GAS v4u*)((bf16*)(ws + WS_ACKV) + ((size_t)4096 + b * LKV + t) * 256 + c8 * 8) = (v4u){pk2(a[0], a[1]), pk2(a[2], a[3]), pk2(c[0], c[1]), pk2(c[2], c[3])}; }
    for (int i = gt; i < 8 * 256 * 8; i += NGT) { const int c8 = i & 7, t = (i >> 3) & 255, b = i >> 11;
        const float* s = ckpe_ + ((size_t)((b * 2 + li) * 256 + t) * 8 + c8) * 8; const f32x4 a = *(const f32x4*)s, c = *(const f32x4*)(s + 4);
        *(GAS v4u*)((bf16*)(ws + WS_KPE) + ((size_t)4096 + b * LKV + t) * 64 + c8 * 8) = (v4u){pk2(a[0], a[1]), pk2(a[2], a[3]), pk2(c[0], c[1]), pk2(c[2], c[3])}; }
}
__device__ __forceinline__ void kpe_pass(Frame& F, const Params& P, int li) {
    unsigned char* ws = PWS;
    const float* KR = (const float*)(ws + WS_Y); const float* ROPE = (const float*)(ws + WS_ROPE);
    bf16* KPE = (bf16*)(ws + WS_KPE);
    const int gt = F.vcu * 512 + F.tid, NGT = F.G * 512;
    for (int i = gt; i < M * 4; i += NGT) {
        const int row = i >> 2, c8 = i & 3;
        const float* s = KR + (size_t)row * 64 + 8 * c8;
        f32x4 a0 = *(const f32x4*)s, a1 = *(const f32x4*)(s + 4), b0 = *(const f32x4*)(s + 32), b1 = *(const f32x4*)(s + 36);
        int drow = row;
        if (row >= M_CTX) { const int lb = (row - M_CTX) >> 11, t = (row - M_CTX) & 2047; drow = M_CTX + lb * LKV + PAST + t;
            const float* cp = ROPE + (size_t)t * 32 + 8 * c8; const float* sp = cp + 65536;
            const f32x4 c0 = *(const f32x4*)cp, c1 = *(const f32x4*)(cp + 4), s0 = *(const f32x4*)sp, s1 = *(const f32x4*)(sp + 4);
            const f32x4 x0 = a0 * c0 - b0 * s0, x1 = a1 * c1 - b1 * s1, y0 = a0 * s0 + b0 * c0, y1 = a1 * s1 + b1 * c1;
            a0 = x0; a1 = x1; b0 = y0; b1 = y1; }
        bf16* d = KPE + (size_t)drow * 64 + 8 * c8;
        *(v4u*)d = (v4u){pk2(a0[0], a0[1]), pk2(a0[2], a0[3]), pk2(a1[0], a1[1]), pk2(a1[2], a1[3])};
        *(v4u*)(d + 32) = (v4u){pk2(b0[0], b0[1]), pk2(b0[2], b0[3]), pk2(b1[0], b1[1]), pk2(b1[2], b1[3])};
    }
}

constexpr float ATT_SCALE = 0.07216878364870322f;
constexpr float ATT_THR = 8.f;
constexpr int AT_V = 0, AT_KN = 49152, AT_KP = 98304, AT_WS = 122880, AT_VB = 16384, AT_KNB = 16384, AT_KPB = 8192;
#define KSWZ(row, colB) ((row) * 256 + ((colB) ^ (((row) & 7) << 4)))
#define KPSWZ(row, colB) ((row) * 128 + ((colB) ^ (((row) & 7) << 4)))
__device__ __forceinline__ void at_partialSM(f32x16& p0, f32x16& p1, float& m_reg, float& mn, float& alpha) {
    constexpr float C = ATT_SCALE * 1.4426950408889634f;
    float pmax = p0[0];
#pragma unroll
    for (int r = 1; r < 16; ++r) pmax = fmaxf(pmax, p0[r]);
#pragma unroll
    for (int r = 0; r < 16; ++r) pmax = fmaxf(pmax, p1[r]);
    { auto rr = __builtin_amdgcn_permlane32_swap(__float_as_uint(pmax), __float_as_uint(pmax), false, false); pmax = fmaxf(__uint_as_float(rr[0]), __uint_as_float(rr[1])); }
    if (__builtin_expect(__all(pmax - m_reg <= ATT_THR / ATT_SCALE), 1)) { mn = m_reg; alpha = 1.f; }
    else { mn = fmaxf(m_reg, pmax); alpha = __builtin_amdgcn_exp2f((m_reg - mn) * C); m_reg = mn; }
    const float mnC = -mn * C;
#pragma unroll
    for (int r = 0; r < 16; ++r) p0[r] = fmaf(p0[r], C, mnC);
#pragma unroll
    for (int r = 0; r < 16; ++r) p1[r] = fmaf(p1[r], C, mnC);
#pragma unroll
    for (int r = 0; r < 16; ++r) p0[r] = __builtin_amdgcn_exp2f(p0[r]);
}
__device__ __forceinline__ void at_finishSM(f32x16& p0, f32x16& p1, float alpha, float& l_reg, bf16x8& pa0, bf16x8& pa1, bf16x8& pa2, bf16x8& pa3) {
#pragma unroll
    for (int r = 0; r < 16; ++r) p1[r] = __builtin_amdgcn_exp2f(p1[r]);
    float ps = 0;
#pragma unroll
    for (int r = 0; r < 16; ++r) ps += p0[r];
#pragma unroll
    for (int r = 0; r < 16; ++r) ps += p1[r];
    { auto rr = __builtin_amdgcn_permlane32_swap(__float_as_uint(ps), __float_as_uint(ps), false, false); ps = __uint_as_float(rr[0]) + __uint_as_float(rr[1]); }
    l_reg = l_reg * alpha + ps;
    PK4(p0, 0, pa0); PK4(p0, 8, pa1); PK4(p1, 0, pa2); PK4(p1, 8, pa3);
}
__device__ __forceinline__ void at_qkt(f32x16& p0, f32x16& p1, const LAS unsigned char* Kn, const LAS unsigned char* Kp, const bf16x8* qr, const int* kb, const int* pb) {
    p0 = f32x16{}; p1 = f32x16{};
#pragma unroll
    for (int d0 = 0; d0 < 8; ++d0) {
        const bf16x8 b0 = *(const LAS bf16x8*)(Kn + kb[d0 & 3] + 128 * (d0 >> 2)), b1 = *(const LAS bf16x8*)(Kn + kb[d0 & 3] + 128 * (d0 >> 2) + 8192);
        p0 = __builtin_amdgcn_mfma_f32_32x32x16_bf16(b0, qr[d0], p0, 0, 0, 0);
        p1 = __builtin_amdgcn_mfma_f32_32x32x16_bf16(b1, qr[d0], p1, 0, 0, 0); }
#pragma unroll
    for (int d0 = 0; d0 < 4; ++d0) {
        const bf16x8 b0 = *(const LAS bf16x8*)(Kp + pb[d0]), b1 = *(const LAS bf16x8*)(Kp + pb[d0] + 4096);
        p0 = __builtin_amdgcn_mfma_f32_32x32x16_bf16(b0, qr[8 + d0], p0, 0, 0, 0);
        p1 = __builtin_amdgcn_mfma_f32_32x32x16_bf16(b1, qr[8 + d0], p1, 0, 0, 0); }
}
template <int D0> __device__ __forceinline__ void at_pv_one(f32x16& od, unsigned vb, bf16x8 pa0, bf16x8 pa1, bf16x8 pa2, bf16x8 pa3) {
    const s16x4 l0 = tr_read<D0 * 512>(vb), h0 = tr_read<D0 * 512 + 2048>(vb), l1 = tr_read<D0 * 512 + 4096>(vb), h1 = tr_read<D0 * 512 + 4096 + 2048>(vb);
    const s16x4 l2 = tr_read<D0 * 512 + 8192>(vb), h2 = tr_read<D0 * 512 + 8192 + 2048>(vb), l3 = tr_read<D0 * 512 + 12288>(vb), h3 = tr_read<D0 * 512 + 12288 + 2048>(vb);
    asm volatile("s_waitcnt lgkmcnt(0)" ::: "memory"); SBAR();
    od = __builtin_amdgcn_mfma_f32_32x32x16_bf16(pa0, PKF(l0, h0), od, 0, 0, 0);
    od = __builtin_amdgcn_mfma_f32_32x32x16_bf16(pa1, PKF(l1, h1), od, 0, 0, 0);
    od = __builtin_amdgcn_mfma_f32_32x32x16_bf16(pa2, PKF(l2, h2), od, 0, 0, 0);
    od = __builtin_amdgcn_mfma_f32_32x32x16_bf16(pa3, PKF(l3, h3), od, 0, 0, 0);
}
__device__ __forceinline__ void at_pv(f32x16* o, unsigned vb, bf16x8 pa0, bf16x8 pa1, bf16x8 pa2, bf16x8 pa3) {
    at_pv_one<0>(o[0], vb, pa0, pa1, pa2, pa3); at_pv_one<1>(o[1], vb, pa0, pa1, pa2, pa3); at_pv_one<2>(o[2], vb, pa0, pa1, pa2, pa3); at_pv_one<3>(o[3], vb, pa0, pa1, pa2, pa3);
}
__device__ __forceinline__ void attn_unit(Frame& F, const bf16* Qrow0  , const bf16* KVh  , const bf16* KPEs  ,
                                          bf16* Orow0, int nkeys, const float* ROPE, int tpos0  ) {
    LAS unsigned char* lds = F.lds;
    const int tid = F.tid, wid = F.wave, lane = F.lane, r32 = lane & 31, hi = lane >> 5;
    LAS float* wsf = (LAS float*)(lds + AT_WS) + wid * 64; LAS float* li_l = wsf; LAS float* al_l = wsf + 32;
    float m_reg = -1e30f, l_reg = 0; f32x16 o[4] = {}; bf16x8 qr[12];
    { const bf16* Qw = Qrow0 + (size_t)(wid * 32 + r32) * 1536 + hi * 8;
#pragma unroll
      for (int d0 = 0; d0 < 12; ++d0) qr[d0] = *(const bf16x8*)(Qw + d0 * 16);
      if (tpos0 >= 0) {
          const int t = tpos0 + wid * 32 + r32;
#pragma unroll
          for (int half = 0; half < 2; ++half) {
              const float* cp = ROPE + (size_t)t * 32 + 16 * half + 8 * hi; const float* sp = cp + 65536;
              const v4u xa = __builtin_bit_cast(v4u, qr[8 + half]), xb = __builtin_bit_cast(v4u, qr[10 + half]);
              float x1[8], x2[8];
              x1[0] = bflo(xa.x); x1[1] = bfhi(xa.x); x1[2] = bflo(xa.y); x1[3] = bfhi(xa.y); x1[4] = bflo(xa.z); x1[5] = bfhi(xa.z); x1[6] = bflo(xa.w); x1[7] = bfhi(xa.w);
              x2[0] = bflo(xb.x); x2[1] = bfhi(xb.x); x2[2] = bflo(xb.y); x2[3] = bfhi(xb.y); x2[4] = bflo(xb.z); x2[5] = bfhi(xb.z); x2[6] = bflo(xb.w); x2[7] = bfhi(xb.w);
              float y1[8], y2[8];
#pragma unroll
              for (int j = 0; j < 8; ++j) { const float c = cp[j], s = sp[j]; y1[j] = x1[j] * c - x2[j] * s; y2[j] = x1[j] * s + x2[j] * c; }
              const v4u wa = {pk2(y1[0], y1[1]), pk2(y1[2], y1[3]), pk2(y1[4], y1[5]), pk2(y1[6], y1[7])}, wb = {pk2(y2[0], y2[1]), pk2(y2[2], y2[3]), pk2(y2[4], y2[5]), pk2(y2[6], y2[7])};
              if (half == 0) { qr[8] = __builtin_bit_cast(bf16x8, wa); qr[10] = __builtin_bit_cast(bf16x8, wb); } else { qr[9] = __builtin_bit_cast(bf16x8, wa); qr[11] = __builtin_bit_cast(bf16x8, wb); }
          }
      } }
    const unsigned vb0 = (unsigned)(uintptr_t)(lds + AT_V) + v_rd_base(lane);
#define AT_OPQ() int l_ = lane; asm volatile("" : "+v"(l_))
#define AT_KADDR() int kbs[4], pbs[4]; { AT_OPQ(); _Pragma("unroll") for (int b = 0; b < 4; ++b) { const int x = (32 * b + 16 * (l_ >> 5)) ^ ((l_ & 7) << 4); kbs[b] = (l_ & 31) * 256 + x; pbs[b] = (l_ & 31) * 128 + x; } }
#define AT_GLDS(gp, ldsoff) __builtin_amdgcn_global_load_lds((const unsigned*)(gp), (LAS unsigned*)(lds + (ldsoff)), 16, 0, 0)
#define AT_DMA_K(t, b) do { AT_OPQ(); const char* kb_ = (const char*)KVh + (size_t)(t) * (64 * 4096); const char* pb_ = (const char*)KPEs + (size_t)(t) * (64 * 128); \
    const int row0_ = 4 * wid + (l_ >> 4), cB0_ = ((l_ & 15) * 16) ^ ((row0_ & 7) << 4), row1_ = row0_ + 32, rowp_ = 8 * wid + (l_ >> 3), cBp_ = ((l_ & 7) * 16) ^ ((rowp_ & 7) << 4); \
    AT_GLDS(kb_ + (unsigned)(row0_ * 4096 + cB0_), AT_KN + (b) * AT_KNB + wid * 1024); AT_GLDS(kb_ + (unsigned)(row1_ * 4096 + cB0_), AT_KN + (b) * AT_KNB + (wid + 8) * 1024); \
    AT_GLDS(pb_ + (unsigned)(rowp_ * 128 + cBp_), AT_KP + (b) * AT_KPB + wid * 1024); } while (0)
#define AT_DMA_V(t, b) do { AT_OPQ(); const char* vb_ = (const char*)KVh + (size_t)(t) * (64 * 4096); \
    const int st_ = 2 * wid + (l_ >> 5), kk_ = (st_ >> 2) * 8 + ((l_ & 31) >> 2), key_ = (kk_ & ~0xC) | ((kk_ & 4) << 1) | ((kk_ & 8) >> 1), col_ = (st_ & 3) * 32 + (l_ & 3) * 8; \
    AT_GLDS(vb_ + (unsigned)(key_ * 4096 + (128 + col_) * 2), AT_V + (b) * AT_VB + wid * 1024); AT_GLDS(vb_ + (unsigned)((key_ + 32) * 4096 + (128 + col_) * 2), AT_V + (b) * AT_VB + (wid + 8) * 1024); } while (0)
#define AT_RESC(a) do { if (__any((a) < 1.f)) { if (hi == 0) al_l[r32] = (a); asm volatile("s_waitcnt lgkmcnt(0)" ::: "memory"); \
    _Pragma("unroll") for (int d = 0; d < 4; ++d) _Pragma("unroll") for (int r = 0; r < 16; ++r) o[d][r] *= al_l[crow(r, hi)]; } } while (0)
#define AT_WAITBAR(N) do { asm volatile("s_waitcnt vmcnt(" #N ") lgkmcnt(0)" ::: "memory"); __builtin_amdgcn_s_barrier(); asm volatile("" ::: "memory"); } while (0)
    f32x16 pA0, pA1, pB0, pB1; float mnA, mnB, alA, alB; bf16x8 pa0, pa1, pa2, pa3; const int NT = nkeys / 64;
    AT_DMA_K(0, 0); AT_DMA_K(1, 1); AT_DMA_V(0, 0); AT_WAITBAR(0);
    int s = 0;
#define AT_S1 (s == 2 ? 0 : s + 1)
#define AT_S2 (s == 0 ? 2 : s - 1)
#define AT_STEP(CUR0, CUR1, MNC, ALC, PRV0, PRV1, ALP, t, MODE) do { \
        if (MODE == 2) { AT_DMA_K((t) + 2, AT_S2); } if (MODE >= 1) { AT_DMA_V((t) + 1, AT_S1); } \
        SBAR(); { AT_KADDR(); at_qkt(CUR0, CUR1, lds + AT_KN + s * AT_KNB, lds + AT_KP + s * AT_KPB, qr, kbs, pbs); } \
        at_finishSM(PRV0, PRV1, ALP, l_reg, pa0, pa1, pa2, pa3); SBAR(); \
        at_pv(o, vb0 + AT_S2 * AT_VB, pa0, pa1, pa2, pa3); at_partialSM(CUR0, CUR1, m_reg, MNC, ALC); \
        AT_RESC(ALC); if (MODE == 2) AT_WAITBAR(5); else if (MODE == 1) AT_WAITBAR(2); else AT_WAITBAR(0); s = AT_S1; } while (0)
    AT_DMA_K(2, 2); AT_DMA_V(1, 1);
    { AT_KADDR(); at_qkt(pA0, pA1, lds + AT_KN, lds + AT_KP, qr, kbs, pbs); } at_partialSM(pA0, pA1, m_reg, mnA, alA);
    AT_WAITBAR(5); s = 1;
    int t = 1;
    for (; t + 4 < NT; t += 2) {
        AT_STEP(pB0, pB1, mnB, alB, pA0, pA1, alA, t, 2);
        AT_STEP(pA0, pA1, mnA, alA, pB0, pB1, alB, t + 1, 2);
    }
    AT_STEP(pB0, pB1, mnB, alB, pA0, pA1, alA, NT - 3, 2);
    AT_STEP(pA0, pA1, mnA, alA, pB0, pB1, alB, NT - 2, 1);
    AT_STEP(pB0, pB1, mnB, alB, pA0, pA1, alA, NT - 1, 0);
    at_finishSM(pB0, pB1, alB, l_reg, pa0, pa1, pa2, pa3); SBAR();
    at_pv(o, vb0 + AT_S2 * AT_VB, pa0, pa1, pa2, pa3);
    if (hi == 0) li_l[r32] = l_reg; asm volatile("s_waitcnt lgkmcnt(0)" ::: "memory");
    float rli[16];
#pragma unroll
    for (int r = 0; r < 16; ++r) rli[r] = __builtin_amdgcn_rcpf(li_l[crow(r, hi)]);
    bf16* Ow = Orow0 + (size_t)(wid * 32) * D;
#pragma unroll
    for (int r = 0; r < 16; r += 2) { const int orow = crow(r, hi);
#pragma unroll
        for (int d0 = 0; d0 < 4; ++d0) { const unsigned w = pk2(o[d0][r] * rli[r], o[d0][r + 1] * rli[r + 1]);
            Ow[(size_t)orow * D + d0 * 32 + r32] = (bf16)w; Ow[(size_t)(orow + 1) * D + d0 * 32 + r32] = (bf16)(w >> 16); } }
#undef AT_GLDS
#undef AT_OPQ
#undef AT_KADDR
#undef AT_DMA_K
#undef AT_DMA_V
#undef AT_RESC
#undef AT_WAITBAR
#undef AT_S1
#undef AT_S2
#undef AT_STEP
}
__device__ __forceinline__ void attn_phase(Frame& F, const Params& P, int li) {
    unsigned char* ws = PWS;
    const bf16* Q = (const bf16*)(ws + WS_Q); const bf16* KV = (const bf16*)(ws + WS_KV); const bf16* KPE = (const bf16*)(ws + WS_KPE);
    bf16* OB = (bf16*)(ws + WS_HB); const float* ROPE = (const float*)(ws + WS_ROPE);
    for (int u = F.vcu; u < 256 + 128; u += F.G) {
        for (int k = 0; k < 2; ++k) {
            int qrow0, kvrow0, nkeys, h, tpos0;
            if (u < 256) { const int id = 2 * u + k, lb = id >> 6, qb = id & 7; h = (id >> 3) & 7; qrow0 = M_CTX + lb * L_LAT + qb * 256; kvrow0 = M_CTX + lb * LKV; nkeys = LKV; tpos0 = qb * 256; }
            else { if (k == 1) break; const int id = u - 256, b = id >> 3; h = id & 7; qrow0 = b * L_CTX; kvrow0 = b * L_CTX; nkeys = L_CTX; tpos0 = -1; }
            __syncthreads();
            attn_unit(F, Q + (size_t)qrow0 * 1536 + h * 192, KV + (size_t)kvrow0 * 2048 + h * 256, KPE + (size_t)kvrow0 * 64, OB + (size_t)qrow0 * D + h * 128, nkeys, ROPE, tpos0);
        }
    }
}

constexpr int N_PHASES = 2 + 2 * 16;
__global__ void __launch_bounds__(NWAVES * 64, 2) hyb_fwd(Params P) {
    extern __shared__ __attribute__((aligned(16))) unsigned char lds_raw[];
    Frame F;
    F.lds = (LAS unsigned char*)lds_raw;
    F.tid = threadIdx.x; F.lane = F.tid & 63; F.wave = __builtin_amdgcn_readfirstlane(F.tid >> 6);
    F.G = gridDim.x; { const int bx = blockIdx.x; F.vcu = (F.G % 8 == 0) ? (bx % 8) * (F.G / 8) + bx / 8 : bx; }
    volatile LAS unsigned* MISC = (volatile LAS unsigned*)(F.lds + LDS_MISC);
    if (F.tid < 64) MISC[F.tid] = 0u;
    if (F.tid < 30) { const unsigned long long v = F.tid < 28 ? (unsigned long long)P.in[F.tid] : (F.tid == 28 ? (unsigned long long)P.out : (unsigned long long)P.ws);
        volatile LAS unsigned* pt = (volatile LAS unsigned*)(F.lds + LDS_PT) + 2 * F.tid; pt[0] = (unsigned)v; pt[1] = (unsigned)(v >> 32); }
    __syncthreads();
    const int use_bar = P.use_bar, ph_hi = P.ph_hi;
    XcdBarrier bar; bar.bar = (unsigned*)(PWS + WS_CTL) + 4096; bar.x = 0; bar.st = nullptr;
    if (use_bar) bar = xcd_barrier_post((unsigned*)(PWS + WS_CTL) + 4096, MISC + 8);

    int dup_done = 0; (void)dup_done;
    for (int ph = P.ph_lo; ph < ph_hi; ++ph) {
#define REFRESH_ID() do { int t_ = threadIdx.x; asm volatile("" : "+v"(t_)); F.tid = t_; F.lane = t_ & 63; F.wave = __builtin_amdgcn_readfirstlane(t_ >> 6); \
          int g_ = gridDim.x, b_ = blockIdx.x; asm volatile("" : "+s"(g_), "+s"(b_)); F.G = g_; F.vcu = (g_ % 8 == 0) ? (b_ % 8) * (g_ / 8) + b_ / 8 : b_; F.bid = b_; } while (0)
        REFRESH_ID();
        unsigned char* ws = PWS;
        bf16* XBF = (bf16*)(POUT + OUT_Y);
        bf16* HB = (bf16*)(ws + WS_HB); bf16* YB = (bf16*)(ws + WS_Y); const bf16* SL = (const bf16*)(ws + WS_SLAB);
        const float* MOD = (const float*)(ws + WS_MOD);
        if (ph == 0) { p0_prologue(F, P); }
        else if (ph == 1) {
            const float* m0 = MOD;
            row_pass(F, PIN(I_XP), PIN(I_XS), true, nullptr, nullptr, nullptr, nullptr, nullptr, PIN(I_NMIXPRE), m0 + 1024, m0, HB, false, true);
        } else {
            const int q = ph - 2, pair = q / 16, r = q % 16; const bool odd = r >= 8; const int l = 2 * pair + (odd ? 1 : 0), k = odd ? r - 8 : r;
            const float* ml = MOD + (size_t)l * 9 * 6144;
            const int kind = k < 3 ? (odd ? 10 + k : (k == 2 ? 8 : k)) : (k == 3 ? 2 : k == 4 ? 3 : k == 5 ? 4 : k == 6 ? 5 : 6);
            if (kind == 0) {
                pg8::Gemm g{HB, (const bf16*)(ws + WS_WINE) + (size_t)pair * EVEN_NP * 1024, M, EVEN_NP, 1024}; pg8::StaticOrder S; S.init(M, EVEN_NP, F.G, F.bid, 1024);
                pg8::EpiBf16<0> E{(bf16*)(ws + WS_BIG), EVEN_NP};
                pg8::gemm_phase<pg8::EpiBf16<0>, pg8::StaticOrder, true, true>(F.lds, g, S, E, F.tid);
            } else if (kind == 1) {
                scan_phase(F, P, pair);
            } else if (kind == 8) {
                scan_combine(F, P, pair);
            } else if (kind == 2) {
                const bf16* W = odd ? (const bf16*)(ws + WS_WOUTO) + (size_t)pair * 1024 * 1024 : (const bf16*)(ws + WS_WOUTE) + (size_t)pair * 1024 * 1024;
                { pg8::Gemm g{HB, W, M, 1024, 1024}; pg8::TailSplitOrder S; S.init(F.bid, 1024, 1);
                  pg8::EpiYsplit E{YB, (bf16*)(ws + WS_SLAB)};
                  pg8::gemm_phase<pg8::EpiYsplit, pg8::TailSplitOrder, true, true>(F.lds, g, S, E, F.tid); }
                REFRESH_ID();
                { pg8::Gemm g{HB, W, M, 1024, 1024}; pg8::TailSplitOrder S; S.init(F.bid, 1024, 2);
                  pg8::EpiYsplit E{YB, (bf16*)(PWS + WS_SLAB)};
                  pg8::gemm_phase<pg8::EpiYsplit, pg8::TailSplitOrder, true, true>(F.lds, g, S, E, F.tid); }
            } else if (kind == 3) {
                row_pass(F, PIN(I_XP), PIN(I_XS), l == 0, XBF, YB, SL, PIN(I_NMIXPOST) + l * 1024, ml + 2048, PIN(I_NMLPPRE) + l * 1024, ml + 4096, ml + 3072, HB, true, true);
            } else if (kind == 4) {
                pg8::Gemm g{HB, (const bf16*)(ws + WS_W1) + (size_t)l * 4096 * 1024, M, FF, 1024}; pg8::StaticOrder S; S.init(M, FF, F.G, F.bid, 1024);
                pg8::EpiBf16<1> E{(bf16*)(ws + WS_BIG), FF};
                pg8::gemm_phase<pg8::EpiBf16<1>, pg8::StaticOrder, true, true>(F.lds, g, S, E, F.tid);
            } else if (kind == 5) {
                { pg8::Gemm g{(const bf16*)(ws + WS_BIG), (const bf16*)(ws + WS_W2) + (size_t)l * 1024 * 4096, M, 1024, FF}; pg8::TailSplitOrder S; S.init(F.bid, FF, 1);
                  pg8::EpiYsplit E{YB, (bf16*)(ws + WS_SLAB)};
                  pg8::gemm_phase<pg8::EpiYsplit, pg8::TailSplitOrder, true, true>(F.lds, g, S, E, F.tid); }
                REFRESH_ID();
                { pg8::Gemm g{(const bf16*)(PWS + WS_BIG), (const bf16*)(PWS + WS_W2) + (size_t)l * 1024 * 4096, M, 1024, FF}; pg8::TailSplitOrder S; S.init(F.bid, FF, 2);
                  pg8::EpiYsplit E{(bf16*)(PWS + WS_Y), (bf16*)(PWS + WS_SLAB)};
                  pg8::gemm_phase<pg8::EpiYsplit, pg8::TailSplitOrder, true, true>(F.lds, g, S, E, F.tid); }
            } else if (kind == 6) {
                const float* mn = ml + 9 * 6144;
                if (l < 3) row_pass(F, nullptr, nullptr, false, XBF, YB, SL, PIN(I_NMLPPOST) + l * 1024, ml + 5120, PIN(I_NMIXPRE) + (l + 1) * 1024, mn + 1024, mn, HB, true, true);
                else { bar.bar = (unsigned*)(PWS + WS_CTL) + 4096; row_pass_final(F, bar, XBF, POUT + OUT_Y, YB, SL, PIN(I_NMLPPOST) + l * 1024, ml + 5120); }
            } else if (kind == 10) {
                pg8::Gemm g{HB, (const bf16*)(ws + WS_WINO) + (size_t)pair * ODD_NP * 1024, M, ODD_NP, 1024}; pg8::StaticOrder S; S.init(M, ODD_NP, F.G, F.bid, 1024);
                pg8::EpiOddIn E{(bf16*)(ws + WS_QN), (bf16*)(ws + WS_ACKV), (float*)(ws + WS_Y), POUT + OUT_CKV, POUT + OUT_KPE,
                                PIN(I_QAN) + pair * 256, PIN(I_KVAN) + pair * 256, pair};
                pg8::gemm_phase<pg8::EpiOddIn, pg8::StaticOrder, false, true>(F.lds, g, S, E, F.tid);
                REFRESH_ID(); cache_pass(F, P, pair);
            } else if (kind == 11) {
                kpe_pass(F, P, pair); REFRESH_ID();
                { pg8::Gemm g{(const bf16*)(ws + WS_QN), (const bf16*)(ws + WS_WQB) + (size_t)pair * 1536 * 256, M, 1536, 256}; pg8::StaticOrder S; S.init(M, 1536, F.G, F.bid, 256);
                  pg8::EpiBf16<0> E{(bf16*)(ws + WS_Q), 1536};
                  pg8::gemm_phase<pg8::EpiBf16<0>, pg8::StaticOrder, true, true>(F.lds, g, S, E, F.tid); }
                REFRESH_ID();
                { pg8::Gemm g{(const bf16*)(ws + WS_ACKV), (const bf16*)(ws + WS_WKVB) + (size_t)pair * 2048 * 256, MKV, 2048, 256}; pg8::StaticOrder S; S.init(MKV, 2048, F.G, F.bid, 256);
                  pg8::EpiBf16<0> E{(bf16*)(ws + WS_KV), 2048};
                  pg8::gemm_phase<pg8::EpiBf16<0>, pg8::StaticOrder, true, true>(F.lds, g, S, E, F.tid); }
            } else if (kind == 12) {
                attn_phase(F, P, pair);
            }
        }
#if defined(HYB_DUP_MASK)
        { int kind_ = -1;
          if (ph == 0) kind_ = 13;
          else if (ph >= 2) { const int q_ = ph - 2, r_ = q_ % 16; const bool odd_ = r_ >= 8; const int k_ = odd_ ? r_ - 8 : r_;
              kind_ = k_ < 3 ? (odd_ ? 10 + k_ : (k_ == 2 ? 8 : k_)) : (k_ == 3 ? 2 : k_ == 4 ? 3 : k_ == 5 ? 4 : k_ == 6 ? 5 : 6); }
          if (kind_ >= 0 && ((HYB_DUP_MASK >> kind_) & 1) && dup_done == 0) { dup_done = 1; if (use_bar) { bar.bar = (unsigned*)(PWS + WS_CTL) + 4096; xcd_barrier(bar); } else { VM_WAIT(); __syncthreads(); } --ph; continue; } }
        dup_done = 0;
        if (((HYB_DUP_MASK >> 14) & 1) && ph + 1 < ph_hi && use_bar) { bar.bar = (unsigned*)(PWS + WS_CTL) + 4096; xcd_barrier(bar); }
#endif
        if (ph + 1 < ph_hi) { if (use_bar) { bar.bar = (unsigned*)(PWS + WS_CTL) + 4096; xcd_barrier(bar); } else { VM_WAIT(); __syncthreads(); } }
    }
}

extern "C" void kernel_launch(void* const* d_in, const int* in_sizes, int n_in, void* d_out, int out_size, void* d_ws, size_t ws_size, hipStream_t stream) {
    static int grid = 0;
    if (grid == 0) {
        if (n_in != 28 || out_size != 27787264 || ws_size < WS_END) { fprintf(stderr, "kernel_launch: unexpected shapes: n_in %d out %d ws %zu (need >= %zu)\n", n_in, out_size, ws_size, (size_t)WS_END); grid = -1; return; }
        int dev = 0, cus = 0, per_cu = 0;
        if (hipGetDevice(&dev) != hipSuccess || hipDeviceGetAttribute(&cus, hipDeviceAttributeMultiprocessorCount, dev) != hipSuccess) { grid = -1; return; }
        if (hipFuncSetAttribute((const void*)hyb_fwd, hipFuncAttributeMaxDynamicSharedMemorySize, LDS_BYTES) != hipSuccess) { fprintf(stderr, "kernel_launch: hipFuncSetAttribute failed\n"); grid = -1; return; }
        if (hipOccupancyMaxActiveBlocksPerMultiprocessor(&per_cu, (const void*)hyb_fwd, NWAVES * 64, LDS_BYTES) != hipSuccess || per_cu < 1) { fprintf(stderr, "kernel_launch: occupancy query reports %d\n", per_cu); }
        (void)hipGetLastError();
        grid = cus;
    }
    if (grid < 0) return;
    (void)hipMemsetAsync((char*)d_ws + WS_CTL, 0, CTL_ZERO_BYTES, stream);
    Params a{};
    for (int i = 0; i < 28; ++i) a.in[i] = (const float*)d_in[i];
    a.out = (float*)d_out; a.ws = (unsigned char*)d_ws;
    a.ph_lo = 0; a.ph_hi = N_PHASES; a.use_bar = 1; a.pad = 0;
    hipLaunchKernelGGL(hyb_fwd, dim3(grid), dim3(NWAVES * 64), LDS_BYTES, stream, a);
    const hipError_t le = hipPeekAtLastError();
    if (le != hipSuccess) fprintf(stderr, "kernel_launch: launch failed: %s\n", hipGetErrorName(le));
}
```

Measured before the change: 3.229 ms.

## Warp-specialize chunked scan into producer/consumer waves with double-buffered LDS tiles

Splits the scan phase's waves into producer waves and consumer waves. Producers load projections from global memory, apply the gating or rotary/decay scaling and write bf16 tiles into double-buffered LDS. Consumers run the MFMA intra-chunk and state-update work with a three-deep software pipeline. Each consumer wave now holds two state accumulator blocks. This is meant to overlap global loads and elementwise prep with matrix math and to drop a full barrier per chunk, at the cost of more LDS and a longer prologue. It also vectorizes the fp32 weight transpose loads, splits the setup_work masks so each weight group can be scheduled separately, and adds an optional sc1 store path.

```diff
diff --git a/kernel.hip b/kernel.hip
--- a/kernel.hip
+++ b/kernel.hip
@@ -68,6 +68,8 @@
                     u32x4 w; w.x = cvt_pk_bf16(v0[0], v0[1]); w.y = cvt_pk_bf16(v0[2], v0[3]); w.z = cvt_pk_bf16(v1[0], v1[1]); w.w = cvt_pk_bf16(v1[2], v1[3]);
 #if defined(HYB_NT_STORE)
                     __builtin_nontemporal_store(w, (u32x4*)(rowp + bj * HALF)); } }
+#elif defined(HYB_SC1_STORE)
+                    asm volatile("global_store_dwordx4 %0, %1, off sc1\n\ts_nop 1" :: "v"((u32x4*)(rowp + bj * HALF)), "v"(w) : "memory"); } }
 #else
                     *(u32x4*)(rowp + bj * HALF) = w; } }
 #endif
@@ -407,8 +409,11 @@
 
 __device__ __forceinline__ void p0_transpose_item(const float* W, int K, int N, bf16* WT, int kb, int n0, int dn0, LAS float* scr, int lane) {
     const int k0 = 64 * kb;
-#pragma unroll 8
-    for (int i = 0; i < 32; ++i) { const int kk = 2 * i + (lane >> 5); scr[kk * 33 + (lane & 31)] = W[(size_t)(k0 + kk) * N + n0 + (lane & 31)]; }
+    f32x4 wv[8];
+#pragma unroll
+    for (int i = 0; i < 8; ++i) wv[i] = *(const f32x4*)(W + (size_t)(k0 + 8 * i + (lane >> 3)) * N + n0 + 4 * (lane & 7));
+#pragma unroll
+    for (int i = 0; i < 8; ++i) { LAS float* d = scr + (8 * i + (lane >> 3)) * 33 + 4 * (lane & 7); d[0] = wv[i][0]; d[1] = wv[i][1]; d[2] = wv[i][2]; d[3] = wv[i][3]; }
     LDS_WAIT(); asm volatile("" ::: "memory");
     const int c = lane & 7;
 #pragma unroll
@@ -419,7 +424,7 @@
 }
 __device__ __forceinline__ int even_col_map(int n0) { return n0 < 1536 ? n0 : (n0 < 1568 ? 3072 + (n0 - 1536) : n0 - 32); }
 
-__device__ __forceinline__ void setup_work(Frame& F, const Params& P, int wgi, int nwg, int lmask, int emask, int omask) {
+__device__ __forceinline__ void setup_work(Frame& F, const Params& P, int wgi, int nwg, int amask  , int mmask  , int eimask  , int eomask  , int omask  ) {
     unsigned char* ws = PWS;
     LAS float* scr = (LAS float*)(F.lds + F.wave * 16384);
     __syncthreads();
@@ -430,9 +435,9 @@
           for (int i = F.tid; i < 9 * 1024; i += 512) { const int n = i >> 10, d = i & 1023; const float cv = n < 8 ? cp_[n * 1024 + d] : cc_[d]; S[i] = siluf(cv); } }
         const float* wada_ = PIN(I_WADA); const float* bada_ = PIN(I_BADA);
         __syncthreads();
-        const int nl = __builtin_popcount(lmask);
+        const int nl = __builtin_popcount(amask);
         for (int uu = wgi; uu < nl * 64; uu += nwg) {
-            int li_ = uu >> 6, l = 0; { int m_ = lmask; for (int k_ = 0; k_ < 4; ++k_) { if (m_ & 1) { if (li_ == 0) { l = k_; break; } --li_; } m_ >>= 1; } }
+            int li_ = uu >> 6, l = 0; { int m_ = amask; for (int k_ = 0; k_ < 4; ++k_) { if (m_ & 1) { if (li_ == 0) { l = k_; break; } --li_; } m_ >>= 1; } }
             const int cb = (uu & 63) * 96;
             if (F.tid < 384) {
                 const int c4 = (F.tid % 24) * 4, part = F.tid / 24;
@@ -461,9 +466,9 @@
         const int I_E = (1024 / 64) * (EVEN_N / 32), I_OE = 16 * 32, I_O = 16 * (ODD_N / 32), I_QB = 4 * 48, I_KVB = 4 * 64, I_M1 = 16 * 128, I_M2 = 64 * 32;
 #pragma unroll
         for (int l = 0; l < 2; ++l) {
-            SEG((emask >> l) & 1, I_E, { const int nb = EVEN_N / 32, kb = q / nb, n0 = (q % nb) * 32;
+            SEG((eimask >> l) & 1, I_E, { const int nb = EVEN_N / 32, kb = q / nb, n0 = (q % nb) * 32;
                 p0_transpose_item(PIN(I_WINE) + (size_t)l * 1024 * EVEN_N, 1024, EVEN_N, (bf16*)(ws + WS_WINE) + (size_t)l * EVEN_NP * 1024, kb, n0, even_col_map(n0), scr, F.lane); });
-            SEG((emask >> l) & 1, I_OE, { const int kb = q / 32, n0 = (q % 32) * 32;
+            SEG((eomask >> l) & 1, I_OE, { const int kb = q / 32, n0 = (q % 32) * 32;
                 p0_transpose_item(PIN(I_WOUTE) + (size_t)l * 1024 * 1024, 1024, 1024, (bf16*)(ws + WS_WOUTE) + (size_t)l * 1024 * 1024, kb, n0, n0, scr, F.lane); });
             SEG((omask >> l) & 1, I_O, { const int nb = ODD_N / 32, kb = q / nb, n0 = (q % nb) * 32;
                 p0_transpose_item(PIN(I_WINO) + (size_t)l * 1024 * ODD_N, 1024, ODD_N, (bf16*)(ws + WS_WINO) + (size_t)l * ODD_NP * 1024, kb, n0, n0, scr, F.lane); });
@@ -476,9 +481,9 @@
         }
 #pragma unroll
         for (int l = 0; l < 4; ++l) {
-            SEG((lmask >> l) & 1, I_M1, { const int kb = q / 128, n0 = (q % 128) * 32;
+            SEG((mmask >> l) & 1, I_M1, { const int kb = q / 128, n0 = (q % 128) * 32;
                 p0_transpose_item(PIN(I_W1) + (size_t)l * 1024 * 4096, 1024, 4096, (bf16*)(ws + WS_W1) + (size_t)l * 4096 * 1024, kb, n0, n0, scr, F.lane); });
-            SEG((lmask >> l) & 1, I_M2, { const int kb = q / 32, n0 = (q % 32) * 32;
+            SEG((mmask >> l) & 1, I_M2, { const int kb = q / 32, n0 = (q % 32) * 32;
                 p0_transpose_item(PIN(I_W2) + (size_t)l * 4096 * 1024, 4096, 1024, (bf16*)(ws + WS_W2) + (size_t)l * 1024 * 4096, kb, n0, n0, scr, F.lane); });
         }
 #undef SEG
@@ -486,13 +491,13 @@
     const int gt = wgi * 512 + F.tid, NGT = nwg * 512;
 #pragma unroll
     for (int l = 0; l < 2; ++l) {
-        if ((emask >> l) & 1) for (int i = gt; i < 224 * 128; i += NGT) *(GAS v4u*)((bf16*)(ws + WS_WINE) + ((size_t)l * EVEN_NP + EVEN_N) * 1024 + (size_t)i * 8) = (v4u){0u, 0u, 0u, 0u};
+        if ((eimask >> l) & 1) for (int i = gt; i < 224 * 128; i += NGT) *(GAS v4u*)((bf16*)(ws + WS_WINE) + ((size_t)l * EVEN_NP + EVEN_N) * 1024 + (size_t)i * 8) = (v4u){0u, 0u, 0u, 0u};
         if ((omask >> l) & 1) for (int i = gt; i < 192 * 128; i += NGT) *(GAS v4u*)((bf16*)(ws + WS_WINO) + ((size_t)l * ODD_NP + ODD_N) * 1024 + (size_t)i * 8) = (v4u){0u, 0u, 0u, 0u};
     }
 }
 __device__ __forceinline__ void p0_prologue(Frame& F, const Params& P) {
     unsigned char* ws = PWS;
-    setup_work(F, P, F.vcu, F.G, 0x5, 0x3, 0x0);
+    setup_work(F, P, F.vcu, F.G, 0x5, 0x5, 0x3, 0x3, 0x0);
     const int gt = F.vcu * 512 + F.tid, NGT = F.G * 512;
     for (int i = gt; i < 2048 * 32; i += NGT) { const int t = i >> 5, j = i & 31; const float inv = powf(10000.0f, -(float)(j & 15) / 16.0f);
         const float ang = (float)(j < 16 ? (t >> 6) : (t & 63)) * inv;
@@ -608,14 +613,17 @@
 __device__ __forceinline__ float fexp(float x) { return __builtin_amdgcn_exp2f(x * 1.4426950408889634f); }
 __device__ __forceinline__ float logsig(float x) { return fminf(x, 0.f) - 0.6931471805599453f * __builtin_amdgcn_logf(1.0f + __builtin_amdgcn_exp2f(-1.4426950408889634f * fabsf(x))); }
 
-constexpr int SC_QD = 0, SC_KI = 8192, SC_VT = 16384, SC_ST = 32768, SC_BT = 49152, SC_GK = 65536, SC_TOT = 69632, SC_DL = 71680, SC_W2 = 71936;
+constexpr int SC_T = 0  , SC_TSZ = 32768, SC_QD = 0, SC_KI = 8192, SC_VT = 16384, SC_ST = 65536, SC_BT = 81920  , SC_TOT = 114688, SC_DL = 115200  ;
 __device__ __forceinline__ void scan_phase(Frame& F, const Params& P, int li) {
     unsigned char* ws = PWS;
     const bf16* PROJ = (const bf16*)(ws + WS_BIG);
     const float* ROPE = (const float*)(ws + WS_ROPE);
     LAS unsigned char* G = F.lds;
     const unsigned gaddr = (unsigned)(uintptr_t)G;
-    const int ri = F.wave >> 2, dq = F.wave & 3;
+    const bool isP = F.wave >= 4; const int gw4 = F.wave & 3;
+    const int ri = gw4 >> 1, dh = gw4 & 1;
+#define SC_BAR() do { asm volatile("s_waitcnt lgkmcnt(0)" ::: "memory"); __builtin_amdgcn_s_barrier(); asm volatile("" ::: "memory"); } while (0)
+#define SC_TOK(c, i) (dir == 0 ? 64 * (c) + (i) : L - 1 - (64 * (c) + (i)))
     for (int u0 = F.bid; u0 < 256; u0 += F.G) for (int kk_ = 0; kk_ < (u0 < 128 ? 1 : 2); ++kk_) {
         __syncthreads();
         const bool lat = u0 < 128; const int u = lat ? u0 : 2 * (u0 - 128) + kk_;
@@ -626,37 +634,115 @@
         bf16* OUT = (bf16*)(ws + (dir == 0 ? WS_Y : WS_HB));
         const float* rdec_p = PIN(I_RDEC); const float* wgk2_p = PIN(I_WGK2); const float* bgk2_p = PIN(I_BGK2);
         const float lgr = gla ? 0.f : -fexp(rdec_p[(li * 2 + dir) * 4 + h]);
-        f32x16 sacc; v4u w2f = {0u, 0u, 0u, 0u}; float gbias = 0.f;
+        f32x16 sacc[2]; sacc[0] = f32x16{}; sacc[1] = f32x16{}; v4u w2f = {0u, 0u, 0u, 0u}; float gbias = 0.f;
         { int t0_ = F.tid; asm volatile("" : "+v"(t0_)); const int lane = t0_ & 63, r32 = lane & 31, hi = lane >> 5;
-          if (gla && F.wave < 4) { const int kcol = h * 64 + 32 * (F.wave & 1) + r32; const float* wp_ = wgk2_p + ((size_t)(li * 2 + dir) * 16 + 8 * hi) * 256 + kcol;
-              w2f = (v4u){pk2(wp_[0], wp_[256]), pk2(wp_[512], wp_[768]), pk2(wp_[1024], wp_[1280]), pk2(wp_[1536], wp_[1792])};
-              gbias = bgk2_p[(li * 2 + dir) * 256 + kcol]; }
-          if (!gla && t0_ < 64) ((LAS float*)(G + SC_DL))[t0_] = fexp(64.0f * lgr);
-          const float* S0 = (gla ? PIN(I_SGLA) : PIN(I_SRET)) + ((size_t)((sb * 2 + li) * 2 + dir) * 4 + h) * 8192;
-          if (lat) {
-#pragma unroll
-              for (int r = 0; r < 16; ++r) sacc[r] = S0[(32 * ri + crow(r, hi)) * 128 + 32 * dq + r32];
-          } else sacc = f32x16{};
-#pragma unroll
-          for (int r = 0; r < 16; r += 2) { const unsigned w = pk2(sacc[r], sacc[r + 1]);
-              LAS unsigned char* sp_ = G + SC_ST + (hi + 4 * ri) * 2048 + dq * 512 + r32 * 2 + ((r >> 3) & 1) * 4096 + ((r & 3) + 4 * ((r >> 2) & 1)) * 64;
-              *(LAS unsigned short*)sp_ = (unsigned short)w; *(LAS unsigned short*)(sp_ + 64) = (unsigned short)(w >> 16); } }
-        v2u pq0, pq1, pk0, pk1; v4u pv0, pv1; v4u pga = {0u, 0u, 0u, 0u};
-#define SC_TOK(s, i) (dir == 0 ? 64 * (s) + (i) : L - 1 - (64 * (s) + (i)))
-#define SC_LOAD(s) do { const unsigned ro_ = (unsigned)(row0 + SC_TOK(s, sti)) * (unsigned)(EVEN_NP * 2); const char* pc_ = (const char*)PROJ; \
-        pq0 = *(const v2u*)(pc_ + (ro_ + (unsigned)(qc + 4 * c4) * 2u)); pq1 = *(const v2u*)(pc_ + (ro_ + (unsigned)(qc + 32 + 4 * c4) * 2u)); \
-        pk0 = *(const v2u*)(pc_ + (ro_ + (unsigned)(kc + 4 * c4) * 2u)); pk1 = *(const v2u*)(pc_ + (ro_ + (unsigned)(kc + 32 + 4 * c4) * 2u)); \
-        pv0 = *(const v4u*)(pc_ + (ro_ + (unsigned)(vc + 16 * c4) * 2u)); pv1 = *(const v4u*)(pc_ + (ro_ + (unsigned)(vc + 16 * c4 + 8) * 2u)); \
-        if (gla && F.wave < 4) pga = *(const v4u*)(pc_ + ((unsigned)(row0 + SC_TOK(s, 32 * (F.wave >> 1) + (lane & 31))) * (unsigned)(EVEN_NP * 2) + (unsigned)(gkc + 8 * (lane >> 5)) * 2u)); } while (0)
-        { int t0_ = F.tid; asm volatile("" : "+v"(t0_)); const int sti = t0_ >> 3, c4 = t0_ & 7, lane = t0_ & 63; SC_LOAD(0); }
-        for (int s = 0; s < NC; ++s) {
+          if (isP) {
+              if (gla) { const int kcol = h * 64 + 32 * (gw4 & 1) + r32; const float* wp_ = wgk2_p + ((size_t)(li * 2 + dir) * 16 + 8 * hi) * 256 + kcol;
+                  w2f = (v4u){pk2(wp_[0], wp_[256]), pk2(wp_[512], wp_[768]), pk2(wp_[1024], wp_[1280]), pk2(wp_[1536], wp_[1792])};
+                  gbias = bgk2_p[(li * 2 + dir) * 256 + kcol]; }
+              else if (t0_ < 256 + 192) ((LAS float*)(G + SC_DL))[t0_ - 256] = fexp(64.0f * lgr);
+          } else {
+              const float* S0 = (gla ? PIN(I_SGLA) : PIN(I_SRET)) + ((size_t)((sb * 2 + li) * 2 + dir) * 4 + h) * 8192;
+              if (lat) {
+#pragma unroll
+                  for (int d = 0; d < 2; ++d)
+#pragma unroll
+                      for (int r = 0; r < 16; ++r) sacc[d][r] = S0[(32 * ri + crow(r, hi)) * 128 + 32 * (2 * dh + d) + r32];
+              }
+#pragma unroll
+              for (int d = 0; d < 2; ++d)
+#pragma unroll
+                  for (int r = 0; r < 16; r += 2) { const unsigned w = pk2(sacc[d][r], sacc[d][r + 1]);
+                      LAS unsigned char* sp_ = G + SC_ST + (hi + 4 * ri) * 2048 + (2 * dh + d) * 512 + r32 * 2 + ((r >> 3) & 1) * 4096 + ((r & 3) + 4 * ((r >> 2) & 1)) * 64;
+                      *(LAS unsigned short*)sp_ = (unsigned short)w; *(LAS unsigned short*)(sp_ + 64) = (unsigned short)(w >> 16); }
+          } }
+        v4u pq0 = {}, pq1 = {}, pk0 = {}, pk1 = {}, pv[4] = {}; v4u pga = {0u, 0u, 0u, 0u}; float cs[16] = {}; float tsum = 0.f;
+#define SC_LOADRAW(c) do { const unsigned ro_ = (unsigned)(row0 + SC_TOK(c, sti)) * (unsigned)(EVEN_NP * 2); const char* pc_ = (const char*)PROJ; \
+        pq0 = *(const v4u*)(pc_ + (ro_ + (unsigned)(qc + 8 * c8) * 2u)); pq1 = *(const v4u*)(pc_ + (ro_ + (unsigned)(qc + 32 + 8 * c8) * 2u)); \
+        pk0 = *(const v4u*)(pc_ + (ro_ + (unsigned)(kc + 8 * c8) * 2u)); pk1 = *(const v4u*)(pc_ + (ro_ + (unsigned)(kc + 32 + 8 * c8) * 2u)); \
+        _Pragma("unroll") for (int m_ = 0; m_ < 4; ++m_) pv[m_] = *(const v4u*)(pc_ + (ro_ + (unsigned)(vc + c8 * 32 + 8 * m_) * 2u)); } while (0)
+#define SC_LOADGK(c) do { pga = *(const v4u*)((const char*)PROJ + ((unsigned)(row0 + SC_TOK(c, 32 * (gw4 >> 1) + r32)) * (unsigned)(EVEN_NP * 2) + (unsigned)(gkc + 8 * hi) * 2u)); } while (0)
+        if (isP && gla) { int t0_ = F.tid; asm volatile("" : "+v"(t0_)); const int r32 = t0_ & 31, hi = (t0_ >> 5) & 1; SC_LOADGK(0); }
+        for (int s = -3; s < NC; ++s) {
             int tid_o = F.tid; asm volatile("" : "+v"(tid_o));
-            const int lane = tid_o & 63, r32 = lane & 31, hi = lane >> 5, sti = tid_o >> 3, c4 = tid_o & 7;
-            const int tok = SC_TOK(s, sti);
-            if (gla) {
-                __syncthreads();
-                float cs[16]; float tsum = 0.f; const int th = F.wave >> 1, kq = 32 * (F.wave & 1) + r32;
-                if (F.wave < 4) {
+            const int lane = tid_o & 63, r32 = lane & 31, hi = lane >> 5, tgp = tid_o & 255, sti = tgp >> 2, c8 = tgp & 3;
+            if (isP) {
+                if (gla && s + 2 >= 0 && s + 2 < NC) {
+                    const int th = gw4 >> 1, kq = 32 * (gw4 & 1) + r32; LAS float* BTw = (LAS float*)(G + SC_BT + ((s + 2) & 1) * 16384);
+                    const float t0v = ((LAS float*)(G + SC_TOT))[kq]; const float pre = th ? t0v : 0.f;
+#pragma unroll
+                    for (int r = 0; r < 16; ++r) BTw[(32 * th + crow(r, hi)) * 64 + kq] = pre + cs[r];
+                    if (th == 1 && hi == 0) ((LAS float*)(G + SC_DL))[((s + 2) % 3) * 64 + kq] = fexp(pre + tsum);
+                }
+                if (s + 1 >= 0 && s + 1 < NC) {
+                    LAS unsigned char* T = G + SC_T + ((s + 1) & 1) * SC_TSZ;
+                    float q[16], kk[16];
+#define UNPK(dst, o, W_) do { const v4u w_ = (W_); dst[o + 0] = bflo(w_[0]); dst[o + 1] = bfhi(w_[0]); dst[o + 2] = bflo(w_[1]); dst[o + 3] = bfhi(w_[1]); dst[o + 4] = bflo(w_[2]); dst[o + 5] = bfhi(w_[2]); dst[o + 6] = bflo(w_[3]); dst[o + 7] = bfhi(w_[3]); } while (0)
+                    UNPK(q, 0, pq0); UNPK(q, 8, pq1); UNPK(kk, 0, pk0); UNPK(kk, 8, pk1);
+                    if (gla) {
+                        const LAS float* BTr = (const LAS float*)(G + SC_BT + ((s + 1) & 1) * 16384) + sti * 64 + 8 * c8;
+                        const f32x4 x0 = *(const LAS f32x4*)BTr, x1 = *(const LAS f32x4*)(BTr + 4), x2 = *(const LAS f32x4*)(BTr + 32), x3 = *(const LAS f32x4*)(BTr + 36);
+#pragma unroll
+                        for (int e = 0; e < 4; ++e) { const float e0 = fexp(x0[e]), e1 = fexp(x1[e]), e2 = fexp(x2[e]), e3 = fexp(x3[e]);
+                            q[e] *= 0.125f * e0; kk[e] *= __builtin_amdgcn_rcpf(e0); q[4 + e] *= 0.125f * e1; kk[4 + e] *= __builtin_amdgcn_rcpf(e1);
+                            q[8 + e] *= 0.125f * e2; kk[8 + e] *= __builtin_amdgcn_rcpf(e2); q[12 + e] *= 0.125f * e3; kk[12 + e] *= __builtin_amdgcn_rcpf(e3); }
+                    } else {
+                        if (lat) {
+                            const float* cp = ROPE + (size_t)SC_TOK(s + 1, sti) * 32 + 8 * c8; const f32x4 c0 = *(const f32x4*)cp, c1 = *(const f32x4*)(cp + 4), s0 = *(const f32x4*)(cp + 65536), s1 = *(const f32x4*)(cp + 65540);
+#pragma unroll
+                            for (int e = 0; e < 8; ++e) { const float c = e < 4 ? c0[e & 3] : c1[e & 3], sn = e < 4 ? s0[e & 3] : s1[e & 3];
+                                const float q1 = q[e], q2 = q[8 + e]; q[e] = q1 * c - q2 * sn; q[8 + e] = q1 * sn + q2 * c;
+                                const float k1 = kk[e], k2 = kk[8 + e]; kk[e] = k1 * c - k2 * sn; kk[8 + e] = k1 * sn + k2 * c; }
+                        }
+                        const float bb = (float)(sti + 1) * lgr, eb = fexp(bb), ek = 0.125f * __builtin_amdgcn_rcpf(eb);
+#pragma unroll
+                        for (int e = 0; e < 16; ++e) { q[e] *= eb; kk[e] *= ek; }
+                    }
+                    *(LAS v4u*)(T + SC_QD + vst(sti, 8 * c8, 2)) = (v4u){pk2(q[0], q[1]), pk2(q[2], q[3]), pk2(q[4], q[5]), pk2(q[6], q[7])};
+                    *(LAS v4u*)(T + SC_QD + vst(sti, 32 + 8 * c8, 2)) = (v4u){pk2(q[8], q[9]), pk2(q[10], q[11]), pk2(q[12], q[13]), pk2(q[14], q[15])};
+                    *(LAS v4u*)(T + SC_KI + vst(sti, 8 * c8, 2)) = (v4u){pk2(kk[0], kk[1]), pk2(kk[2], kk[3]), pk2(kk[4], kk[5]), pk2(kk[6], kk[7])};
+                    *(LAS v4u*)(T + SC_KI + vst(sti, 32 + 8 * c8, 2)) = (v4u){pk2(kk[8], kk[9]), pk2(kk[10], kk[11]), pk2(kk[12], kk[13]), pk2(kk[14], kk[15])};
+#pragma unroll
+                    for (int m = 0; m < 4; ++m) *(LAS v4u*)(T + SC_VT + vst(sti, c8 * 32 + 8 * m, 4)) = pv[m];
+                }
+                if (s + 2 >= 0 && s + 2 < NC) SC_LOADRAW(s + 2);
+            } else if (s >= 0) {
+                LAS unsigned char* T = G + SC_T + (s & 1) * SC_TSZ; const unsigned taddr = gaddr + SC_T + (s & 1) * SC_TSZ;
+                bf16x8 qf[4]; bf16x8 pa0, pa1, pa2, pa3;
+                { const int qb_ = vst_row(32 * ri + r32, 2) + 16 * hi;
+                  qf[0] = *(const LAS bf16x8*)(T + SC_QD + qb_); qf[1] = *(const LAS bf16x8*)(T + SC_QD + qb_ + 32); qf[2] = *(const LAS bf16x8*)(T + SC_QD + qb_ + 512); qf[3] = *(const LAS bf16x8*)(T + SC_QD + qb_ + 544); }
+                { f32x16 p0 = {}, p1 = {};
+                  const int kb0 = vst_row(r32, 2) + 16 * hi, kb1 = vst_row(32 + r32, 2) + 16 * hi;
+                  { const bf16x8 a0 = *(const LAS bf16x8*)(T + SC_KI + kb0), a1 = *(const LAS bf16x8*)(T + SC_KI + kb0 + 32), a2 = *(const LAS bf16x8*)(T + SC_KI + kb0 + 512), a3 = *(const LAS bf16x8*)(T + SC_KI + kb0 + 544);
+                    p0 = __builtin_amdgcn_mfma_f32_32x32x16_bf16(a0, qf[0], p0, 0, 0, 0); p0 = __builtin_amdgcn_mfma_f32_32x32x16_bf16(a1, qf[1], p0, 0, 0, 0);
+                    p0 = __builtin_amdgcn_mfma_f32_32x32x16_bf16(a2, qf[2], p0, 0, 0, 0); p0 = __builtin_amdgcn_mfma_f32_32x32x16_bf16(a3, qf[3], p0, 0, 0, 0); }
+                  if (ri == 1) {
+                      const bf16x8 c0 = *(const LAS bf16x8*)(T + SC_KI + kb1), c1 = *(const LAS bf16x8*)(T + SC_KI + kb1 + 32), c2 = *(const LAS bf16x8*)(T + SC_KI + kb1 + 512), c3 = *(const LAS bf16x8*)(T + SC_KI + kb1 + 544);
+                      p1 = __builtin_amdgcn_mfma_f32_32x32x16_bf16(c0, qf[0], p1, 0, 0, 0); p1 = __builtin_amdgcn_mfma_f32_32x32x16_bf16(c1, qf[1], p1, 0, 0, 0);
+                      p1 = __builtin_amdgcn_mfma_f32_32x32x16_bf16(c2, qf[2], p1, 0, 0, 0); p1 = __builtin_amdgcn_mfma_f32_32x32x16_bf16(c3, qf[3], p1, 0, 0, 0); }
+#pragma unroll
+                  for (int r = 0; r < 16; ++r) { const bool keep = crow(r, hi) <= r32; if (ri == 0) { p0[r] = keep ? p0[r] : 0.f; } else { p1[r] = keep ? p1[r] : 0.f; } }
+                  PK4(p0, 0, pa0); PK4(p0, 8, pa1); PK4(p1, 0, pa2); PK4(p1, 8, pa3); }
+                const unsigned vb = taddr + SC_VT + v_rd_base(lane) + dh * 1024, sbv = gaddr + SC_ST + v_rd_base(lane) + dh * 1024;
+#define SC_FR4(dst, base, d) do { const s16x4 l0_ = tr_read<(d) * 512>(base), h0_ = tr_read<(d) * 512 + 2048>(base), l1_ = tr_read<(d) * 512 + 4096>(base), h1_ = tr_read<(d) * 512 + 4096 + 2048>(base); \
+                  const s16x4 l2_ = tr_read<(d) * 512 + 8192>(base), h2_ = tr_read<(d) * 512 + 8192 + 2048>(base), l3_ = tr_read<(d) * 512 + 12288>(base), h3_ = tr_read<(d) * 512 + 12288 + 2048>(base); \
+                  asm volatile("s_waitcnt lgkmcnt(0)" ::: "memory"); SBAR(); \
+                  dst[0] = PKF(l0_, h0_); dst[1] = PKF(l1_, h1_); dst[2] = PKF(l2_, h2_); dst[3] = PKF(l3_, h3_); } while (0)
+#define SC_OBLK(d) do { bf16x8 vf_[4], sf_[4]; SC_FR4(vf_, vb, d); SC_FR4(sf_, sbv, d); f32x16 o_ = {}; \
+                  o_ = __builtin_amdgcn_mfma_f32_32x32x16_bf16(pa0, vf_[0], o_, 0, 0, 0); o_ = __builtin_amdgcn_mfma_f32_32x32x16_bf16(pa1, vf_[1], o_, 0, 0, 0); \
+                  if (ri == 1) { o_ = __builtin_amdgcn_mfma_f32_32x32x16_bf16(pa2, vf_[2], o_, 0, 0, 0); o_ = __builtin_amdgcn_mfma_f32_32x32x16_bf16(pa3, vf_[3], o_, 0, 0, 0); } \
+                  o_ = __builtin_amdgcn_mfma_f32_32x32x16_bf16(qf[0], sf_[0], o_, 0, 0, 0); o_ = __builtin_amdgcn_mfma_f32_32x32x16_bf16(qf[1], sf_[1], o_, 0, 0, 0); \
+                  o_ = __builtin_amdgcn_mfma_f32_32x32x16_bf16(qf[2], sf_[2], o_, 0, 0, 0); o_ = __builtin_amdgcn_mfma_f32_32x32x16_bf16(qf[3], sf_[3], o_, 0, 0, 0); \
+                  char* dst_ = (char*)OUT; \
+                  _Pragma("unroll") for (int r = 0; r < 16; r += 2) { const int i_ = 32 * ri + crow(r, hi); const int t_ = SC_TOK(s, i_); const unsigned w_ = pk2(o_[r], o_[r + 1]); \
+                      const unsigned a_ = (unsigned)(row0 + t_) * (unsigned)(D * 2) + (unsigned)(hh * 128 + 64 * dh + 32 * (d) + r32) * 2u; \
+                      *(bf16*)(dst_ + a_) = (bf16)w_; *(bf16*)(dst_ + (dir == 0 ? a_ + (unsigned)(D * 2) : a_ - (unsigned)(D * 2))) = (bf16)(w_ >> 16); } SBAR(); } while (0)
+                SC_OBLK(0); SC_OBLK(1);
+            }
+            SC_BAR();
+            if (isP) {
+                if (gla && s + 3 < NC) {
+                    const int th = gw4 >> 1, kq = 32 * (gw4 & 1) + r32;
                     f32x16 gp;
 #pragma unroll
                     for (int r = 0; r < 16; ++r) gp[r] = gbias;
@@ -677,100 +763,43 @@
                         acc_ += g4[j] + o4[j]; }
                     tsum = acc_;
                     if (hi == 0) ((LAS float*)(G + SC_TOT))[th * 64 + kq] = tsum;
+                    if (s + 4 < NC) SC_LOADGK(s + 4);
                 }
-                LDS_WAIT(); __syncthreads();
-                if (F.wave < 4) {
-                    const float t0v = ((LAS float*)(G + SC_TOT))[kq]; const float pre = th ? t0v : 0.f;
-#pragma unroll
-                    for (int r = 0; r < 16; ++r) ((LAS float*)(G + SC_BT))[(32 * th + crow(r, hi)) * 64 + kq] = pre + cs[r];
-                    if (th == 1 && hi == 0) ((LAS float*)(G + SC_DL))[kq] = fexp(pre + tsum);
-                }
-                LDS_WAIT(); __syncthreads();
-            } else { __syncthreads(); }
-            {
-                float q[8], kk[8];
-                q[0] = bflo(pq0.x); q[1] = bfhi(pq0.x); q[2] = bflo(pq0.y); q[3] = bfhi(pq0.y); q[4] = bflo(pq1.x); q[5] = bfhi(pq1.x); q[6] = bflo(pq1.y); q[7] = bfhi(pq1.y);
-                kk[0] = bflo(pk0.x); kk[1] = bfhi(pk0.x); kk[2] = bflo(pk0.y); kk[3] = bfhi(pk0.y); kk[4] = bflo(pk1.x); kk[5] = bfhi(pk1.x); kk[6] = bflo(pk1.y); kk[7] = bfhi(pk1.y);
-                if (gla) {
-                    const f32x4 x0 = *(const LAS f32x4*)((LAS float*)(G + SC_BT) + sti * 64 + 4 * c4), x1 = *(const LAS f32x4*)((LAS float*)(G + SC_BT) + sti * 64 + 32 + 4 * c4);
-#pragma unroll
-                    for (int e = 0; e < 4; ++e) { const float e0 = fexp(x0[e]), e1 = fexp(x1[e]);
-                        q[e] *= 0.125f * e0; kk[e] *= __builtin_amdgcn_rcpf(e0); q[4 + e] *= 0.125f * e1; kk[4 + e] *= __builtin_amdgcn_rcpf(e1); }
-                } else {
-                    if (lat) {
-                        const float* cp = ROPE + (size_t)tok * 32 + 4 * c4; const f32x4 cv = *(const f32x4*)cp, sv = *(const f32x4*)(cp + 65536);
-#pragma unroll
-                        for (int e = 0; e < 4; ++e) { const float c = cv[e], sn = sv[e];
-                            const float q1 = q[e], q2 = q[4 + e]; q[e] = q1 * c - q2 * sn; q[4 + e] = q1 * sn + q2 * c;
-                            const float k1 = kk[e], k2 = kk[4 + e]; kk[e] = k1 * c - k2 * sn; kk[4 + e] = k1 * sn + k2 * c; }
-                    }
-                    const float bb = (float)(sti + 1) * lgr, eb = fexp(bb), ek = 0.125f * __builtin_amdgcn_rcpf(eb);
-#pragma unroll
-                    for (int e = 0; e < 8; ++e) { q[e] *= eb; kk[e] *= ek; }
-                }
-                *(LAS v2u*)(G + SC_QD + vst(sti, 4 * c4, 2)) = (v2u){pk2(q[0], q[1]), pk2(q[2], q[3])};
-                *(LAS v2u*)(G + SC_QD + vst(sti, 32 + 4 * c4, 2)) = (v2u){pk2(q[4], q[5]), pk2(q[6], q[7])};
-                *(LAS v2u*)(G + SC_KI + vst(sti, 4 * c4, 2)) = (v2u){pk2(kk[0], kk[1]), pk2(kk[2], kk[3])};
-                *(LAS v2u*)(G + SC_KI + vst(sti, 32 + 4 * c4, 2)) = (v2u){pk2(kk[4], kk[5]), pk2(kk[6], kk[7])};
-                *(LAS v4u*)(G + SC_VT + vst(sti, 16 * c4, 4)) = pv0; *(LAS v4u*)(G + SC_VT + vst(sti, 16 * c4 + 8, 4)) = pv1;
+            } else if (s >= 0) {
+                const unsigned taddr = gaddr + SC_T + (s & 1) * SC_TSZ;
+                const unsigned vb = taddr + SC_VT + v_rd_base(lane) + dh * 1024, kt = taddr + SC_KI + v_rd_base(lane) + ri * 512;
+                bf16x8 kf[4];
+                { const s16x4 l0_ = tr_read<0>(kt), h0_ = tr_read<1024>(kt), l1_ = tr_read<2048>(kt), h1_ = tr_read<2048 + 1024>(kt), l2_ = tr_read<4096>(kt), h2_ = tr_read<4096 + 1024>(kt), l3_ = tr_read<6144>(kt), h3_ = tr_read<6144 + 1024>(kt);
+                  asm volatile("s_waitcnt lgkmcnt(0)" ::: "memory"); SBAR();
+                  kf[0] = PKF(l0_, h0_); kf[1] = PKF(l1_, h1_); kf[2] = PKF(l2_, h2_); kf[3] = PKF(l3_, h3_); }
+                const int stb_ = (hi + 4 * ri) * 2048 + (2 * dh) * 512 + r32 * 2;
+                const LAS float* DLr = (const LAS float*)(G + SC_DL) + (s % 3) * 64;
+#define SC_SBLK(d) do { bf16x8 vf_[4]; SC_FR4(vf_, vb, d); \
+                  _Pragma("unroll") for (int ks = 0; ks < 4; ++ks) sacc[d] = __builtin_amdgcn_mfma_f32_32x32x16_bf16(kf[ks], vf_[ks], sacc[d], 0, 0, 0); \
+                  _Pragma("unroll") for (int r = 0; r < 16; r += 2) { const int dk = 32 * ri + crow(r, hi); const float dl0 = DLr[dk], dl1 = DLr[dk + 1]; \
+                      sacc[d][r] *= dl0; sacc[d][r + 1] *= dl1; const unsigned w_ = pk2(sacc[d][r], sacc[d][r + 1]); \
+                      LAS unsigned char* sp_ = G + SC_ST + stb_ + (d) * 512 + ((r >> 3) & 1) * 4096 + ((r & 3) + 4 * ((r >> 2) & 1)) * 64; \
+                      *(LAS unsigned short*)sp_ = (unsigned short)w_; *(LAS unsigned short*)(sp_ + 64) = (unsigned short)(w_ >> 16); } SBAR(); } while (0)
+                SC_SBLK(0); SC_SBLK(1);
             }
-            LDS_WAIT(); __syncthreads();
-            if (s + 1 < NC) SC_LOAD(s + 1);
-            bf16x8 qf[4]; bf16x8 pa0, pa1, pa2, pa3;
-            { const int qb_ = vst_row(32 * ri + r32, 2) + 16 * hi;
-              qf[0] = *(const LAS bf16x8*)(G + SC_QD + qb_); qf[1] = *(const LAS bf16x8*)(G + SC_QD + qb_ + 32); qf[2] = *(const LAS bf16x8*)(G + SC_QD + qb_ + 512); qf[3] = *(const LAS bf16x8*)(G + SC_QD + qb_ + 544); }
-            { f32x16 p0 = {}, p1 = {};
-              const int kb0 = vst_row(r32, 2) + 16 * hi, kb1 = vst_row(32 + r32, 2) + 16 * hi;
-              { const bf16x8 a0 = *(const LAS bf16x8*)(G + SC_KI + kb0), a1 = *(const LAS bf16x8*)(G + SC_KI + kb0 + 32), a2 = *(const LAS bf16x8*)(G + SC_KI + kb0 + 512), a3 = *(const LAS bf16x8*)(G + SC_KI + kb0 + 544);
-                p0 = __builtin_amdgcn_mfma_f32_32x32x16_bf16(a0, qf[0], p0, 0, 0, 0); p0 = __builtin_amdgcn_mfma_f32_32x32x16_bf16(a1, qf[1], p0, 0, 0, 0);
-                p0 = __builtin_amdgcn_mfma_f32_32x32x16_bf16(a2, qf[2], p0, 0, 0, 0); p0 = __builtin_amdgcn_mfma_f32_32x32x16_bf16(a3, qf[3], p0, 0, 0, 0); }
-              if (ri == 1) {
-                  const bf16x8 c0 = *(const LAS bf16x8*)(G + SC_KI + kb1), c1 = *(const LAS bf16x8*)(G + SC_KI + kb1 + 32), c2 = *(const LAS bf16x8*)(G + SC_KI + kb1 + 512), c3 = *(const LAS bf16x8*)(G + SC_KI + kb1 + 544);
-                  p1 = __builtin_amdgcn_mfma_f32_32x32x16_bf16(c0, qf[0], p1, 0, 0, 0); p1 = __builtin_amdgcn_mfma_f32_32x32x16_bf16(c1, qf[1], p1, 0, 0, 0);
-                  p1 = __builtin_amdgcn_mfma_f32_32x32x16_bf16(c2, qf[2], p1, 0, 0, 0); p1 = __builtin_amdgcn_mfma_f32_32x32x16_bf16(c3, qf[3], p1, 0, 0, 0); }
-#pragma unroll
-              for (int r = 0; r < 16; ++r) { const bool keep = crow(r, hi) <= r32; if (ri == 0) { p0[r] = keep ? p0[r] : 0.f; } else { p1[r] = keep ? p1[r] : 0.f; } }
-              PK4(p0, 0, pa0); PK4(p0, 8, pa1); PK4(p1, 0, pa2); PK4(p1, 8, pa3); }
-            const unsigned vb = gaddr + SC_VT + v_rd_base(lane) + dq * 512, sbv = gaddr + SC_ST + v_rd_base(lane) + dq * 512;
-#define SC_FR4(dst, base) do { const s16x4 l0_ = tr_read<0>(base), h0_ = tr_read<2048>(base), l1_ = tr_read<4096>(base), h1_ = tr_read<4096 + 2048>(base); \
-              const s16x4 l2_ = tr_read<8192>(base), h2_ = tr_read<8192 + 2048>(base), l3_ = tr_read<12288>(base), h3_ = tr_read<12288 + 2048>(base); \
-              asm volatile("s_waitcnt lgkmcnt(0)" ::: "memory"); SBAR(); \
-              dst[0] = PKF(l0_, h0_); dst[1] = PKF(l1_, h1_); dst[2] = PKF(l2_, h2_); dst[3] = PKF(l3_, h3_); } while (0)
-            bf16x8 vf_[4];
-            { bf16x8 sf_[4]; SC_FR4(vf_, vb); SC_FR4(sf_, sbv); f32x16 o_ = {};
-              o_ = __builtin_amdgcn_mfma_f32_32x32x16_bf16(pa0, vf_[0], o_, 0, 0, 0); o_ = __builtin_amdgcn_mfma_f32_32x32x16_bf16(pa1, vf_[1], o_, 0, 0, 0);
-              if (ri == 1) { o_ = __builtin_amdgcn_mfma_f32_32x32x16_bf16(pa2, vf_[2], o_, 0, 0, 0); o_ = __builtin_amdgcn_mfma_f32_32x32x16_bf16(pa3, vf_[3], o_, 0, 0, 0); }
-              o_ = __builtin_amdgcn_mfma_f32_32x32x16_bf16(qf[0], sf_[0], o_, 0, 0, 0); o_ = __builtin_amdgcn_mfma_f32_32x32x16_bf16(qf[1], sf_[1], o_, 0, 0, 0);
-              o_ = __builtin_amdgcn_mfma_f32_32x32x16_bf16(qf[2], sf_[2], o_, 0, 0, 0); o_ = __builtin_amdgcn_mfma_f32_32x32x16_bf16(qf[3], sf_[3], o_, 0, 0, 0);
-              char* dst_ = (char*)OUT;
-#pragma unroll
-              for (int r = 0; r < 16; r += 2) { const int i_ = 32 * ri + crow(r, hi); const int t_ = SC_TOK(s, i_); const unsigned w_ = pk2(o_[r], o_[r + 1]);
-                  const unsigned a_ = (unsigned)(row0 + t_) * (unsigned)(D * 2) + (unsigned)(hh * 128 + 32 * dq + r32) * 2u;
-                  *(bf16*)(dst_ + a_) = (bf16)w_; *(bf16*)(dst_ + (dir == 0 ? a_ + (unsigned)(D * 2) : a_ - (unsigned)(D * 2))) = (bf16)(w_ >> 16); } }
-            __syncthreads();
-            { const unsigned kt = gaddr + SC_KI + v_rd_base(lane) + ri * 512;
-              bf16x8 kf[4];
-              { const s16x4 l0_ = tr_read<0>(kt), h0_ = tr_read<1024>(kt), l1_ = tr_read<2048>(kt), h1_ = tr_read<2048 + 1024>(kt), l2_ = tr_read<4096>(kt), h2_ = tr_read<4096 + 1024>(kt), l3_ = tr_read<6144>(kt), h3_ = tr_read<6144 + 1024>(kt);
-                asm volatile("s_waitcnt lgkmcnt(0)" ::: "memory"); SBAR();
-                kf[0] = PKF(l0_, h0_); kf[1] = PKF(l1_, h1_); kf[2] = PKF(l2_, h2_); kf[3] = PKF(l3_, h3_); }
-#pragma unroll
-              for (int ks = 0; ks < 4; ++ks) sacc = __builtin_amdgcn_mfma_f32_32x32x16_bf16(kf[ks], vf_[ks], sacc, 0, 0, 0);
-              const int stb_ = (hi + 4 * ri) * 2048 + dq * 512 + r32 * 2;
-#pragma unroll
-              for (int r = 0; r < 16; r += 2) { const int dk = 32 * ri + crow(r, hi); const float dl0 = ((LAS float*)(G + SC_DL))[dk], dl1 = ((LAS float*)(G + SC_DL))[dk + 1];
-                  sacc[r] *= dl0; sacc[r + 1] *= dl1; const unsigned w_ = pk2(sacc[r], sacc[r + 1]);
-                  LAS unsigned char* sp_ = G + SC_ST + stb_ + ((r >> 3) & 1) * 4096 + ((r & 3) + 4 * ((r >> 2) & 1)) * 64;
-                  *(LAS unsigned short*)sp_ = (unsigned short)w_; *(LAS unsigned short*)(sp_ + 64) = (unsigned short)(w_ >> 16); } }
+            SC_BAR();
         }
-        if (!lat) { int l2 = F.lane; asm volatile("" : "+v"(l2)); const int r32 = l2 & 31, hi = l2 >> 5; float* SO = POUT + (gla ? OUT_SGLA : OUT_SRET) + ((size_t)((sb * 2 + li) * 2 + dir) * 4 + h) * 8192;
-#pragma unroll
-            for (int r = 0; r < 16; ++r) SO[(32 * ri + crow(r, hi)) * 128 + 32 * dq + r32] = sacc[r]; }
+        if (!lat && !isP) { int l2 = F.lane; asm volatile("" : "+v"(l2)); const int r32 = l2 & 31, hi = l2 >> 5; float* SO = POUT + (gla ? OUT_SGLA : OUT_SRET) + ((size_t)((sb * 2 + li) * 2 + dir) * 4 + h) * 8192;
+#pragma unroll
+            for (int d = 0; d < 2; ++d)
+#pragma unroll
+                for (int r = 0; r < 16; ++r) SO[(32 * ri + crow(r, hi)) * 128 + 32 * (2 * dh + d) + r32] = sacc[d][r]; }
     }
 #undef SC_TOK
-#undef SC_LOAD
+#undef SC_BAR
+#undef SC_LOADRAW
+#undef SC_LOADGK
+#undef UNPK
 #undef SC_FR4
-    if (F.G == 256 && F.bid >= 128) { if (li == 0) setup_work(F, P, F.bid - 128, 128, 0x2, 0x0, 0x1); else setup_work(F, P, F.bid - 128, 128, 0x8, 0x0, 0x2); }
-    else if (F.G != 256) { if (li == 0) setup_work(F, P, F.bid, F.G, 0x2, 0x0, 0x1); else setup_work(F, P, F.bid, F.G, 0x8, 0x0, 0x2); }
+#undef SC_OBLK
+#undef SC_SBLK
+    if (F.G == 256 && F.bid >= 128) { if (li == 0) setup_work(F, P, F.bid - 128, 128, 0x2, 0x2, 0x0, 0x0, 0x1); else setup_work(F, P, F.bid - 128, 128, 0x8, 0x8, 0x0, 0x0, 0x2); }
+    else if (F.G != 256) { if (li == 0) setup_work(F, P, F.bid, F.G, 0x2, 0x2, 0x0, 0x0, 0x1); else setup_work(F, P, F.bid, F.G, 0x8, 0x8, 0x0, 0x0, 0x2); }
 }
 __device__ __forceinline__ void scan_combine(Frame& F, const Params& P, int li) {
     unsigned char* ws = PWS;
```

Result: faster. 3.150 ms (-2.4%).
